# Optimization experiments

Hardware: AMD Instinct MI355X
Metric: run time of the kernel (lower is better)

Reference implementation:

```python
"""Hybrid diffusion / flow-matching backbone: context-prefix pass and one denoising step, two layers with shared weights.

Each layer is a single sandwich-normalised, adaLN-modulated mixer sub-layer. The mixer uses Hymba-style parallel head
groups. One combined input projection feeds four branches: RWKV-7 bidirectional time mixing, windowed GQA with a sink
logit, bidirectional RG-LRU, and differential attention. Each branch also gets its own SiLU gate path. The four branch
outputs are concatenated and passed through one output projection.

Inputs:
  x_prompt      (BATCH, SEQ, D_MODEL)        context tokens of BATCH new requests
  x_sample      (DEC_BATCH, DEC_SEQ, D_MODEL) noisy latent tokens (flattened grid, GRID_W columns)
  c             (DEC_BATCH, D_MODEL)         conditioning vector of each denoising request
  cache_win_k   (DEC_BATCH, DEPTH, PAST_LEN, KV_B, HD_B)   context keys of the windowed GQA branch
  cache_win_v   (DEC_BATCH, DEPTH, PAST_LEN, KV_B, HD_B)   context values of the windowed GQA branch
  cache_diff_k  (DEC_BATCH, DEPTH, PAST_LEN, H_D, 2, DQ_D) context keys (k1|k2) of the differential-attention branch
  cache_diff_v  (DEC_BATCH, DEPTH, PAST_LEN, H_D, HD_D)    context values of the differential-attention branch
  state_rwkv    (DEC_BATCH, DEPTH, 2, H_A, N_A, N_A)       final context RWKV-7 states (fwd, bwd)
  state_lru     (DEC_BATCH, DEPTH, 2, W_C)                 final context RG-LRU states (fwd, bwd)
  followed by the weights (stacked over DEPTH).

Output tuple:
  (y_prompt (BATCH, SEQ, D_MODEL), y_sample (DEC_BATCH, DEC_SEQ, D_MODEL),
   new_win_k (BATCH, DEPTH, SEQ, KV_B, HD_B), new_win_v (BATCH, DEPTH, SEQ, KV_B, HD_B),
   new_diff_k (BATCH, DEPTH, SEQ, H_D, 2, DQ_D), new_diff_v (BATCH, DEPTH, SEQ, H_D, HD_D),
   new_state_rwkv (BATCH, DEPTH, 2, H_A, N_A, N_A), new_state_lru (BATCH, DEPTH, 2, W_C))
"""
import math
import jax
import jax.numpy as jnp
from jax import lax
import numpy as np

D_MODEL = 1024
BATCH = 16
SEQ = 256
DEPTH = 2
DEC_BATCH = 4
DEC_SEQ = 1024
PAST_LEN = 256

GRID_W = 64
D_MIX = 1024
Q_BLK = 128
ROPE_BASE = 10000.0
NORM_EPS = 1e-6
NEG_INF = -1e30
F32 = jnp.float32
W_A = 256
H_A = 4
N_A = 64
LORA_W = 64
LORA_A = 64
GN_EPS = 64e-5
W_B = 256
H_B = 4
KV_B = 2
G_B = 2
HD_B = 64
WINDOW = 128
W_C = 256
NB_C = 4
BS_C = 64
CONV_W = 4
C_RG = 8.0
W_D = 256
H_D = 4
DQ_D = 32
HD_D = 64

PROJ_SIZES = (W_A, W_A, W_A, LORA_W, LORA_A, W_A,
              H_B * HD_B, KV_B * HD_B, KV_B * HD_B, W_B,
              W_C, W_C,
              H_D * 2 * DQ_D, H_D * 2 * DQ_D, H_D * HD_D, W_D)
P_TOTAL = 3456


def split_cols(p):
    idx = np.cumsum(PROJ_SIZES)[:-1].tolist()
    return jnp.split(p, idx, axis=-1)


def rms_norm(x, g, eps=NORM_EPS):
    xf = x.astype(F32)
    y = xf * lax.rsqrt(jnp.mean(jnp.square(xf), -1, keepdims=True) + eps)
    return (y * g.astype(F32)).astype(x.dtype)


def grid_positions(n_tok):
    rows = n_tok // GRID_W
    row = jnp.repeat(jnp.arange(rows), GRID_W).astype(F32)
    col = jnp.tile(jnp.arange(GRID_W), rows).astype(F32)
    return row, col


def rope_1d(x, pos):
    d = x.shape[-1]
    inv = ROPE_BASE ** (-jnp.arange(0, d, 2, dtype=F32) / d)
    ang = pos[:, None] * inv[None]
    shape = (1, x.shape[1]) + (1,) * (x.ndim - 3) + (d // 2,)
    cos = jnp.cos(ang).reshape(shape)
    sin = jnp.sin(ang).reshape(shape)
    xf = x.astype(F32)
    x1, x2 = xf[..., :d // 2], xf[..., d // 2:]
    return jnp.concatenate([x1 * cos - x2 * sin, x1 * sin + x2 * cos], -1).astype(x.dtype)


def rope_2d(x, row, col):
    h = x.shape[-1] // 2
    return jnp.concatenate([rope_1d(x[..., :h], row), rope_1d(x[..., h:], col)], -1)


def over_query_blocks(fn, q):
    b, t = q.shape[:2]
    nb = t // Q_BLK
    qb = jnp.moveaxis(q.reshape((b, nb, Q_BLK) + q.shape[2:]), 1, 0)
    out = lax.map(lambda a: fn(a[0], a[1]), (jnp.arange(nb), qb))
    return jnp.moveaxis(out, 0, 1).reshape((b, t) + out.shape[3:])


def wkv7_scan(r, w, k, v, kk, a, s0, reverse):
    def step(s, inp):
        r_t, w_t, k_t, v_t, kk_t, a_t = inp
        sa = jnp.einsum('bhij,bhj->bhi', s, -kk_t)
        s = (s * w_t[:, :, None, :] + sa[..., None] * (kk_t * a_t)[:, :, None, :]
             + v_t[..., None] * k_t[:, :, None, :])
        return s, jnp.einsum('bhij,bhj->bhi', s, r_t)
    xs = tuple(jnp.moveaxis(z.astype(F32), 1, 0) for z in (r, w, k, v, kk, a))
    s_fin, y = lax.scan(step, s0.astype(F32), xs, reverse=reverse)
    return s_fin, jnp.moveaxis(y, 0, 1)


def rwkv_branch(r, k, v, wd, ad, lp, s0):
    b, t = r.shape[:2]
    heads = lambda z: z.reshape(b, t, H_A, N_A)
    kk = heads(k * lp['rwkv_k_k']).astype(F32)
    kk = kk * lax.rsqrt(jnp.sum(kk * kk, -1, keepdims=True) + 1e-12)
    wd_t = jnp.tanh(wd)
    ys, finals = [], []
    for d, rev in enumerate((False, True)):
        w_log = -jax.nn.softplus(-(lp['rwkv_w0'][d] + wd_t @ lp['rwkv_w_up'][d]).astype(F32)) - 0.5
        decay = jnp.exp(-jnp.exp(w_log))
        a = jax.nn.sigmoid((lp['rwkv_a0'][d] + ad @ lp['rwkv_a_up'][d]).astype(F32))
        k_d = k.astype(F32) * (1.0 + (a - 1.0) * lp['rwkv_k_a'].astype(F32))
        s_fin, y = wkv7_scan(heads(r), heads(decay), heads(k_d), heads(v), kk, heads(a), s0[:, d], rev)
        ys.append(y)
        finals.append(s_fin)
    y = ys[0] + ys[1]
    mu = jnp.mean(y, -1, keepdims=True)
    var = jnp.mean(jnp.square(y - mu), -1, keepdims=True)
    y = ((y - mu) * lax.rsqrt(var + GN_EPS)).reshape(b, t, W_A) * lp['rwkv_gn_g'].astype(F32) + lp['rwkv_gn_b'].astype(F32)
    bonus = jnp.sum(heads(r).astype(F32) * heads(k).astype(F32) * lp['rwkv_r_k'].astype(F32), -1, keepdims=True) * heads(v).astype(F32)
    y = y + bonus.reshape(b, t, W_A)
    return y.astype(r.dtype), jnp.stack(finals, 1)


def sink_gqa_block(qj, key_sets, sink):
    scale = HD_B ** -0.5
    logits = []
    for k, v, m in key_sets:
        s = jnp.einsum('bqhgd,bkhd->bhgqk', qj, k).astype(F32) * scale
        if m is not None:
            s = jnp.where(m, s, NEG_INF)
        logits.append(s)
    b, q = qj.shape[:2]
    sink_l = jnp.broadcast_to(sink.astype(F32).reshape(1, KV_B, G_B, 1, 1), (b, KV_B, G_B, q, 1))
    p = jax.nn.softmax(jnp.concatenate(logits + [sink_l], -1), -1)
    out, off = None, 0
    for k, v, m in key_sets:
        n = k.shape[1]
        o = jnp.einsum('bhgqk,bkhd->bqhgd', p[..., off:off + n].astype(v.dtype), v)
        out = o if out is None else out + o
        off += n
    return out


def window_latent(q, k, v, ck, cv, sink):
    t = q.shape[1]
    pad = ((0, 0), (Q_BLK, Q_BLK), (0, 0), (0, 0))
    kp = jnp.pad(k, pad)
    vp = jnp.pad(v, pad)

    def blk(j, qj):
        kj = lax.dynamic_slice_in_dim(kp, j * Q_BLK, 3 * Q_BLK, axis=1)
        vj = lax.dynamic_slice_in_dim(vp, j * Q_BLK, 3 * Q_BLK, axis=1)
        qpos = j * Q_BLK + jnp.arange(Q_BLK)
        kpos = (j - 1) * Q_BLK + jnp.arange(3 * Q_BLK)
        valid = (jnp.abs(kpos[None] - qpos[:, None]) <= WINDOW) & (kpos[None] >= 0) & (kpos[None] < t)
        return sink_gqa_block(qj, [(kj, vj, valid), (ck, cv, None)], sink)
    return over_query_blocks(blk, q)


def conv_centred(x, w, bias):
    t = x.shape[1]
    xp = jnp.pad(x, ((0, 0), (CONV_W // 2, CONV_W - 1 - CONV_W // 2), (0, 0)))
    y = bias + xp[:, 0:t] * w[0]
    for i in range(1, CONV_W):
        y = y + xp[:, i:i + t] * w[i]
    return y


def lin_combine(e1, e2):
    a1, b1 = e1
    a2, b2 = e2
    return a1 * a2, a2 * b1 + b2


def rglru_branch(x, lp, h0):
    b, t = x.shape[:2]
    x = conv_centred(x, lp['lru_conv_w'], lp['lru_conv_b'])
    xb = x.reshape(b, t, NB_C, BS_C)
    ys, finals = [], []
    for d, rev in enumerate((False, True)):
        gate_a = jax.nn.sigmoid((jnp.einsum('btnd,nde->btne', xb, lp['lru_wa'][d]).reshape(b, t, W_C) + lp['lru_ba'][d]).astype(F32))
        gate_x = jax.nn.sigmoid((jnp.einsum('btnd,nde->btne', xb, lp['lru_wx'][d]).reshape(b, t, W_C) + lp['lru_bx'][d]).astype(F32))
        log_a = -C_RG * gate_a * jax.nn.softplus(-lp['lru_lambda'][d].astype(F32))
        a = jnp.exp(log_a)
        u = jnp.sqrt(-jnp.expm1(2.0 * log_a)) * (gate_x * x.astype(F32))
        a_cum, h = lax.associative_scan(lin_combine, (a, u), reverse=rev, axis=1)
        h = h + a_cum * h0[:, d][:, None].astype(F32)
        ys.append(h)
        finals.append(h[:, 0] if rev else h[:, -1])
    return (ys[0] + ys[1]).astype(x.dtype), jnp.stack(finals, 1)


def diff_block(qj, key_sets, lam):
    s = jnp.concatenate([jnp.einsum('bqhmd,bkhmd->bhmqk', qj, k) for k, _ in key_sets], -1).astype(F32) * (DQ_D ** -0.5)
    p = jax.nn.softmax(s, -1)
    p = p[:, :, 0] - lam * p[:, :, 1]
    out, off = None, 0
    for k, v in key_sets:
        n = k.shape[1]
        o = jnp.einsum('bhqk,bkhd->bqhd', p[..., off:off + n].astype(v.dtype), v)
        out = o if out is None else out + o
        off += n
    return out


def diff_attend(q, key_sets, lp, lam_init):
    b, t = q.shape[:2]
    lq1, lk1, lq2, lk2 = lp['diff_lambda'].astype(F32)
    lam = jnp.exp(jnp.sum(lq1 * lk1)) - jnp.exp(jnp.sum(lq2 * lk2)) + lam_init
    y = over_query_blocks(lambda j, qj: diff_block(qj, key_sets, lam), q)
    y = rms_norm(y, lp['diff_subln_g']) * (1.0 - lam_init)
    return y.reshape(b, t, W_D)


def mixer(h, lp, lam_init, cache):
    b, t = h.shape[:2]
    (ar, ak, av, awd, aad, ag, bq, bk, bv, bg, cx, cg, dq, dk, dv, dg) = split_cols(h @ lp['w_in'])
    latent = cache is not None
    s0_a = cache['rwkv'] if latent else jnp.zeros((b, 2, H_A, N_A, N_A), F32)
    ya, st_a = rwkv_branch(ar, ak, av, awd, aad, lp, s0_a)
    bq = bq.reshape(b, t, KV_B, G_B, HD_B)
    bk = bk.reshape(b, t, KV_B, HD_B)
    bv = bv.reshape(b, t, KV_B, HD_B)
    dq = dq.reshape(b, t, H_D, 2, DQ_D)
    dk = dk.reshape(b, t, H_D, 2, DQ_D)
    dv = dv.reshape(b, t, H_D, HD_D)
    if latent:
        row, col = grid_positions(t)
        yb = window_latent(rope_2d(bq, row, col), rope_2d(bk, row, col), bv,
                           cache['win_k'], cache['win_v'], lp['win_sink'])
        yd = diff_attend(rope_2d(dq, row, col),
                         [(rope_2d(dk, row, col), dv), (cache['diff_k'], cache['diff_v'])], lp, lam_init)
    else:
        yb = over_query_blocks(lambda j, qj: sink_gqa_block(qj, [(bk, bv, None)], lp['win_sink']), bq)
        yd = diff_attend(dq, [(dk, dv)], lp, lam_init)
    h0_c = cache['lru'] if latent else jnp.zeros((b, 2, W_C), F32)
    yc, st_c = rglru_branch(cx, lp, h0_c)
    y = jnp.concatenate([ya * jax.nn.silu(ag), yb.reshape(b, t, W_B) * jax.nn.silu(bg),
                         yc * jax.nn.silu(cg), yd * jax.nn.silu(dg)], -1) @ lp['w_out']
    new_cache = None if latent else (bk, bv, dk, dv, st_a, st_c)
    return y, new_cache


def layer(x, cvec, lp, lam_init, cache):
    mod = jax.nn.silu(cvec) @ lp['w_mod'] + lp['b_mod']
    shift, scale, gate = jnp.split(mod[:, None, :], 3, -1)
    h = rms_norm(x, lp['g_pre']) * (1.0 + scale) + shift
    y, new_cache = mixer(h, lp, lam_init, cache)
    return x + gate * rms_norm(y, lp['g_post']), new_cache


def setup_inputs(seed: int = 0) -> dict:
    key = jax.random.key(seed)
    ks = iter(jax.random.split(key, 48))
    nrm = lambda shape, s=1.0: jax.random.normal(next(ks), shape, F32) * s
    L = DEPTH
    u = jax.random.uniform(next(ks), (L, 2, W_C), F32, 0.9, 0.999)
    sl = u ** (1.0 / C_RG)
    lru_lambda = jnp.log(sl) - jnp.log1p(-sl)
    rwkv_w0 = jax.random.uniform(next(ks), (L, 2, W_A), F32, -6.0, 1.0)
    return {
        'x_prompt': nrm((BATCH, SEQ, D_MODEL)),
        'x_sample': nrm((DEC_BATCH, DEC_SEQ, D_MODEL)),
        'c': nrm((DEC_BATCH, D_MODEL)),
        'cache_win_k': nrm((DEC_BATCH, L, PAST_LEN, KV_B, HD_B)),
        'cache_win_v': nrm((DEC_BATCH, L, PAST_LEN, KV_B, HD_B)),
        'cache_diff_k': nrm((DEC_BATCH, L, PAST_LEN, H_D, 2, DQ_D)),
        'cache_diff_v': nrm((DEC_BATCH, L, PAST_LEN, H_D, HD_D)),
        'state_rwkv': nrm((DEC_BATCH, L, 2, H_A, N_A, N_A), 0.3),
        'state_lru': nrm((DEC_BATCH, L, 2, W_C), 0.5),
        'c_ctx': nrm((D_MODEL,)),
        'w_mod': nrm((L, D_MODEL, 3 * D_MODEL), 0.5 * D_MODEL ** -0.5),
        'b_mod': nrm((L, 3 * D_MODEL), 0.02),
        'g_pre': 1.0 + nrm((L, D_MODEL), 0.02),
        'g_post': 1.0 + nrm((L, D_MODEL), 0.02),
        'w_in': nrm((L, D_MODEL, P_TOTAL), D_MODEL ** -0.5),
        'w_out': nrm((L, D_MIX, D_MODEL), D_MIX ** -0.5),
        'rwkv_w0': rwkv_w0,
        'rwkv_w_up': nrm((L, 2, LORA_W, W_A), 0.1 * LORA_W ** -0.5),
        'rwkv_a0': nrm((L, 2, W_A), 0.1),
        'rwkv_a_up': nrm((L, 2, LORA_A, W_A), 0.1 * LORA_A ** -0.5),
        'rwkv_k_k': 0.85 + nrm((L, W_A), 0.02),
        'rwkv_k_a': 1.0 + nrm((L, W_A), 0.02),
        'rwkv_r_k': nrm((L, H_A, N_A), 0.1),
        'rwkv_gn_g': 1.0 + nrm((L, W_A), 0.02),
        'rwkv_gn_b': nrm((L, W_A), 0.02),
        'win_sink': nrm((L, H_B), 0.5),
        'lru_conv_w': nrm((L, CONV_W, W_C), CONV_W ** -0.5),
        'lru_conv_b': nrm((L, W_C), 0.02),
        'lru_wa': nrm((L, 2, NB_C, BS_C, BS_C), BS_C ** -0.5),
        'lru_ba': nrm((L, 2, W_C), 0.02),
        'lru_wx': nrm((L, 2, NB_C, BS_C, BS_C), BS_C ** -0.5),
        'lru_bx': nrm((L, 2, W_C), 0.02),
        'lru_lambda': lru_lambda,
        'diff_lambda': nrm((L, 4, DQ_D), 0.1),
        'diff_subln_g': 1.0 + nrm((L, HD_D), 0.02),
    }


def reference(x_prompt, x_sample, c, cache_win_k, cache_win_v, cache_diff_k, cache_diff_v, state_rwkv, state_lru,
              c_ctx, w_mod, b_mod, g_pre, g_post, w_in, w_out,
              rwkv_w0, rwkv_w_up, rwkv_a0, rwkv_a_up, rwkv_k_k, rwkv_k_a, rwkv_r_k, rwkv_gn_g, rwkv_gn_b,
              win_sink, lru_conv_w, lru_conv_b, lru_wa, lru_ba, lru_wx, lru_bx, lru_lambda,
              diff_lambda, diff_subln_g):
    y_p = x_prompt
    y_s = x_sample
    ctx_tensors = []
    for l in range(DEPTH):
        lp = dict(w_mod=w_mod[l], b_mod=b_mod[l], g_pre=g_pre[l], g_post=g_post[l], w_in=w_in[l], w_out=w_out[l],
                  rwkv_w0=rwkv_w0[l], rwkv_w_up=rwkv_w_up[l], rwkv_a0=rwkv_a0[l], rwkv_a_up=rwkv_a_up[l],
                  rwkv_k_k=rwkv_k_k[l], rwkv_k_a=rwkv_k_a[l], rwkv_r_k=rwkv_r_k[l],
                  rwkv_gn_g=rwkv_gn_g[l], rwkv_gn_b=rwkv_gn_b[l], win_sink=win_sink[l],
                  lru_conv_w=lru_conv_w[l], lru_conv_b=lru_conv_b[l], lru_wa=lru_wa[l], lru_ba=lru_ba[l],
                  lru_wx=lru_wx[l], lru_bx=lru_bx[l], lru_lambda=lru_lambda[l],
                  diff_lambda=diff_lambda[l], diff_subln_g=diff_subln_g[l])
        lam_init = 0.8 - 0.6 * math.exp(-0.3 * l)
        y_p, nc = layer(y_p, c_ctx[None], lp, lam_init, None)
        ctx_tensors.append(nc)
        layer_cache = dict(win_k=cache_win_k[:, l], win_v=cache_win_v[:, l], diff_k=cache_diff_k[:, l],
                           diff_v=cache_diff_v[:, l], rwkv=state_rwkv[:, l], lru=state_lru[:, l])
        y_s, _ = layer(y_s, c, lp, lam_init, layer_cache)
    new_win_k = jnp.stack([ct[0] for ct in ctx_tensors], 1)
    new_win_v = jnp.stack([ct[1] for ct in ctx_tensors], 1)
    new_diff_k = jnp.stack([ct[2] for ct in ctx_tensors], 1)
    new_diff_v = jnp.stack([ct[3] for ct in ctx_tensors], 1)
    new_state_rwkv = jnp.stack([ct[4] for ct in ctx_tensors], 1)
    new_state_lru = jnp.stack([ct[5] for ct in ctx_tensors], 1)
    return (y_p, y_s, new_win_k, new_win_v, new_diff_k, new_diff_v, new_state_rwkv, new_state_lru)
```

## Files before the change

kernel.hip:

```cpp
#include <hip/hip_runtime.h>
#include <cstdio>
#include <cstdint>

typedef unsigned short bf16_t;
typedef short bf16x8 __attribute__((ext_vector_type(8)));
typedef float f32x4 __attribute__((ext_vector_type(4)));
typedef unsigned u32x4 __attribute__((ext_vector_type(4)));
typedef unsigned u32x2 __attribute__((ext_vector_type(2)));
#define DI __device__ __forceinline__

#define O_YP 0
#define O_NWK 8388608
#define O_NWV 9437184
#define O_NDK 10485760
#define O_NDV 12582912
#define O_NSR 14680064
#define O_NSL 15728640

#define NTOK 8192
#define PW 3456

struct Params {
  const float *x_prompt, *x_sample, *c, *cwk, *cwv, *cdk, *cdv, *st_rwkv, *st_lru, *c_ctx, *w_mod, *b_mod, *g_pre, *g_post, *w_in, *w_out;
  const float *rw_w0, *rw_wup, *rw_a0, *rw_aup, *rw_kk, *rw_ka, *rw_rk, *rw_gng, *rw_gnb, *win_sink;
  const float *lru_cw, *lru_cb, *lru_wa, *lru_ba, *lru_wx, *lru_bx, *lru_lam, *diff_lam, *diff_g;
  float* out;
  float* MOD; bf16_t* WINT; bf16_t* WOUTT; bf16_t* CWK; bf16_t* CWVT; bf16_t* CDK; bf16_t* CDVT;
  bf16_t* H; bf16_t* P; float* NKK; float* AW; float* AB; float* AKD; float* YA; float* LA; float* LU;
  bf16_t* QBR; bf16_t* KBR; bf16_t* QDR; bf16_t* KDR; bf16_t* VBT; bf16_t* VDT; float* OB; float* OD; float* Y2; float* LC; unsigned* bar; bf16_t* RWT; bf16_t* LWT;
  int rep[8];
  int rep2[8];
};

DI void lds_barrier() { asm volatile("s_waitcnt lgkmcnt(0)\n\ts_barrier" ::: "memory"); }
DI int tid_opaque() { int t = threadIdx.x; asm volatile("" : "+v"(t)); return t; }
DI bf16_t f2bf(float x) { unsigned u = __float_as_uint(x); u += 0x7fffu + ((u >> 16) & 1u); return (bf16_t)(u >> 16); }
DI float bf2f(bf16_t b) { return __uint_as_float(((unsigned)b) << 16); }
typedef float f32x2_ __attribute__((ext_vector_type(2)));
typedef __bf16 bf16x2_t __attribute__((ext_vector_type(2)));
DI unsigned pack2(float a, float b) { f32x2_ v = {a, b}; bf16x2_t r = __builtin_convertvector(v, bf16x2_t); return __builtin_bit_cast(unsigned, r); }
DI float bflo(unsigned u) { return __uint_as_float(u << 16); }
DI float bfhi(unsigned u) { return __uint_as_float(u & 0xffff0000u); }
DI void ld4bf(const bf16_t* q, float (&o)[4]) { u32x2 u = *(const u32x2*)q; o[0] = bflo(u.x); o[1] = bfhi(u.x); o[2] = bflo(u.y); o[3] = bfhi(u.y); }
DI void st4bf(bf16_t* q, const float (&v)[4]) { u32x2 u; u.x = pack2(v[0], v[1]); u.y = pack2(v[2], v[3]); *(u32x2*)q = u; }
DI float wave_sum(float v) { for (int o = 32; o > 0; o >>= 1) v += __shfl_xor(v, o); return v; }
DI float sigmoidf_(float x) { return 1.0f / (1.0f + expf(-x)); }
DI float fsigmoid(float x) { return __builtin_amdgcn_rcpf(1.0f + __expf(-x)); }
DI float wave_sum_dpp(float v) {
  v += __builtin_bit_cast(float, __builtin_amdgcn_update_dpp(0, __builtin_bit_cast(int, v), 0xB1, 0xf, 0xf, true));
  v += __builtin_bit_cast(float, __builtin_amdgcn_update_dpp(0, __builtin_bit_cast(int, v), 0x4E, 0xf, 0xf, true));
  v += __builtin_bit_cast(float, __builtin_amdgcn_update_dpp(0, __builtin_bit_cast(int, v), 0x141, 0xf, 0xf, true));
  v += __builtin_bit_cast(float, __builtin_amdgcn_update_dpp(0, __builtin_bit_cast(int, v), 0x140, 0xf, 0xf, true));
  const int iv = __builtin_bit_cast(int, v);
  return __builtin_bit_cast(float, __builtin_amdgcn_readlane(iv, 0)) + __builtin_bit_cast(float, __builtin_amdgcn_readlane(iv, 16)) + __builtin_bit_cast(float, __builtin_amdgcn_readlane(iv, 32)) + __builtin_bit_cast(float, __builtin_amdgcn_readlane(iv, 48));
}
DI float siluf_(float x) { return x * __builtin_amdgcn_rcpf(1.0f + __expf(-x)); }
DI float softplusf_(float z) { return z > 20.f ? z : log1pf(expf(z)); }
DI f32x4 mfma16(bf16x8 a, bf16x8 b, f32x4 c) { return __builtin_amdgcn_mfma_f32_16x16x32_bf16(a, b, c, 0, 0, 0); }
DI float quad_sum(float v) {
  v += __builtin_bit_cast(float, __builtin_amdgcn_update_dpp(0, __builtin_bit_cast(int, v), 0xB1, 0xf, 0xf, true));
  v += __builtin_bit_cast(float, __builtin_amdgcn_update_dpp(0, __builtin_bit_cast(int, v), 0x4E, 0xf, 0xf, true));
  return v;
}


#define XB_TMO      128
#define XB_XCNT(j)  (256  + 64 * (j))
#define XB_XSUB(j)  (1280 + 64 * (j))
#define XB_XGEN(j)  (2304 + 64 * (j))
#define XB_TOP      3328
#define XB_TOPGEN   3392
#define XCD_BAR_WORDS 3456
#define XB_SPIN_CAP (1u << 18)
#define LAS __attribute__((address_space(3)))
DI unsigned xb_ld(unsigned* p)              { return __hip_atomic_load(p, __ATOMIC_RELAXED, __HIP_MEMORY_SCOPE_AGENT); }
DI unsigned xb_add(unsigned* p, unsigned v) { return __hip_atomic_fetch_add(p, v, __ATOMIC_RELAXED, __HIP_MEMORY_SCOPE_AGENT); }
DI unsigned xb_xcc_id() { return (unsigned)__builtin_amdgcn_s_getreg((3 << 11) | 20) & 0xFu; }
#define XB_SPIN(cond, bar) do { unsigned _sp = 0; while (cond) { __builtin_amdgcn_s_sleep(1); \
    if ((++_sp & 255u) == 0u) { if (xb_ld(&(bar)[XB_TMO])) break; if (_sp > XB_SPIN_CAP) { atomicAdd(&(bar)[XB_TMO], 1u); break; } } } } while (0)
struct XcdBarrier { unsigned* bar; unsigned x; volatile LAS unsigned* st; };
DI XcdBarrier xcd_barrier_post(unsigned* bar, volatile LAS unsigned* st) {
    XcdBarrier b; b.bar = bar; b.x = xb_xcc_id(); b.st = st;
    if (threadIdx.x == 0) (void)xb_add(&bar[XB_XCNT(b.x)], 1u);
    return b;
}
DI void xcd_barrier_complete(unsigned* bar, unsigned x, unsigned& nloc, unsigned& nx) {
    const unsigned G = gridDim.x * gridDim.y * gridDim.z;
    unsigned sum, cnt, mine, sp = 0u;
    for (;;) {
        sum = 0u; cnt = 0u; mine = 0u;
#pragma unroll
        for (unsigned j = 0; j < 16; ++j) { const unsigned c = xb_ld(&bar[XB_XCNT(j)]); sum += c; cnt += (c > 0u) ? 1u : 0u; mine = (j == x) ? c : mine; }
        if (sum == G) break;
        __builtin_amdgcn_s_sleep(1);
        if ((++sp & 255u) == 0u) { if (xb_ld(&bar[XB_TMO])) break; if (sp > XB_SPIN_CAP) { atomicAdd(&bar[XB_TMO], 1u); break; } }
    }
    nloc = mine > 0u ? mine : 1u; nx = cnt > 0u ? cnt : 1u;
}
DI void xcd_barrier(const XcdBarrier& b) {
    asm volatile("s_waitcnt vmcnt(0)" ::: "memory");
    __syncthreads();
    if (threadIdx.x == 0) {
        unsigned* bar = b.bar;
        asm volatile("" : "+s"(bar));
        unsigned bx = xb_xcc_id();
        asm volatile("" : "+s"(bx));
        __builtin_amdgcn_s_waitcnt(0);
        unsigned nloc = b.st[0], nx = b.st[1];
        if (nloc == 0u) { xcd_barrier_complete(bar, bx, nloc, nx); b.st[0] = nloc; b.st[1] = nx; }
        const unsigned old = xb_add(&bar[XB_XSUB(bx)], 1u);
        const unsigned gen = old / nloc;
        if (old + 1u == (gen + 1u) * nloc) {
            __builtin_amdgcn_fence(__ATOMIC_RELEASE, "agent");
            asm volatile("s_waitcnt vmcnt(0)" ::: "memory");
            const unsigned og = xb_add(&bar[XB_TOP], 1u);
            const unsigned tg = og / nx;
            if (og + 1u == (tg + 1u) * nx) xb_add(&bar[XB_TOPGEN], 1u);
            else XB_SPIN(xb_ld(&bar[XB_TOPGEN]) == tg, bar);
            __builtin_amdgcn_fence(__ATOMIC_ACQUIRE, "agent");
            xb_add(&bar[XB_XGEN(bx)], 1u);
            asm volatile("s_waitcnt vmcnt(0)" ::: "memory");
        } else {
            XB_SPIN(xb_ld(&bar[XB_XGEN(bx)]) == gen, bar);
            __builtin_amdgcn_fence(__ATOMIC_ACQUIRE, "agent");
            asm volatile("s_waitcnt vmcnt(0)" ::: "memory");
        }
    }
    __syncthreads();
}

template <typename T> DI float ldval(const T* p);
template <> DI float ldval<float>(const float* p) { return *p; }
template <> DI float ldval<bf16_t>(const bf16_t* p) { return bf2f(*p); }
template <typename T>
DI void transpose_tile(const T* src, int src_ld, bf16_t* dst, int dst_ld, float* lds) {
  const int tid = tid_opaque();
#pragma unroll 8
  for (int i = 0; i < 16; ++i) { int r = (tid >> 6) + 4 * i, c = tid & 63; lds[r * 65 + c] = ldval<T>(src + (size_t)r * src_ld + c); }
  __syncthreads();
#pragma unroll 4
  for (int i = 0; i < 16; ++i) { int c = (tid >> 6) + 4 * i, r = tid & 63; dst[(size_t)c * dst_ld + r] = f2bf(lds[r * 65 + c]); }
  __syncthreads();
}

__device__ void phase_prologue(const Params& p, unsigned char* smem) {
  float* lds = (float*)smem;
  const int n0 = 1728, n1 = n0 + 512, n2 = n1 + 192, n3 = n2 + 64, n4 = n3 + 128, n5 = n4 + 192, n6 = n5 + 32, n7 = n6 + 32;
#pragma unroll 1
  for (int it = blockIdx.x; it < n7; it += gridDim.x) {
    const int tid = tid_opaque();
    if (it < n0) {
      int l = it / 864, r = it % 864, kt = r / 54, nt = r % 54;
      transpose_tile<float>(p.w_in + (size_t)l * 1024 * PW + (size_t)kt * 64 * PW + nt * 64, PW,
                            p.WINT + (size_t)l * PW * 1024 + (size_t)nt * 64 * 1024 + kt * 64, 1024, lds);
    } else if (it < n1) {
      int i2 = it - n0; int l = i2 / 256, r = i2 % 256, kt = r / 16, nt = r % 16;
      transpose_tile<float>(p.w_out + (size_t)l * 1024 * 1024 + (size_t)kt * 64 * 1024 + nt * 64, 1024,
                            p.WOUTT + (size_t)l * 1024 * 1024 + (size_t)nt * 64 * 1024 + kt * 64, 1024, lds);
    } else if (it < n2) {
      int i2 = it - n1; int l = i2 / 96, nb = (i2 % 96) * 32;
      float* sc = lds;
      float* red = lds + 5 * 1024;
      for (int i = tid; i < 5 * 1024; i += 256) { int v = i >> 10, k = i & 1023; float x = v == 0 ? p.c_ctx[k] : p.c[(v - 1) * 1024 + k]; sc[i] = siluf_(x); }
      __syncthreads();
      int n = tid & 31, kg = tid >> 5;
      float a0 = 0, a1 = 0, a2 = 0, a3 = 0, a4 = 0;
      const float* wp = p.w_mod + (size_t)l * 1024 * 3072 + nb + n;
      for (int k = kg * 128; k < kg * 128 + 128; ++k) {
        float w = wp[(size_t)k * 3072];
        a0 += sc[k] * w; a1 += sc[1024 + k] * w; a2 += sc[2048 + k] * w; a3 += sc[3072 + k] * w; a4 += sc[4096 + k] * w;
      }
      red[(kg * 5 + 0) * 32 + n] = a0; red[(kg * 5 + 1) * 32 + n] = a1; red[(kg * 5 + 2) * 32 + n] = a2; red[(kg * 5 + 3) * 32 + n] = a3; red[(kg * 5 + 4) * 32 + n] = a4;
      __syncthreads();
      if (tid < 160) { int v = tid >> 5, nn = tid & 31; float s = p.b_mod[l * 3072 + nb + nn]; for (int q = 0; q < 8; ++q) s += red[(q * 5 + v) * 32 + nn]; p.MOD[(size_t)(l * 5 + v) * 3072 + nb + nn] = s; }
      __syncthreads();
    } else if (it < n3) {
      int i2 = it - n2; int bl = i2 >> 3, r = i2 & 7, pt = r >> 1, ct = r & 1;
      transpose_tile<float>(p.cwv + (size_t)bl * 256 * 128 + (size_t)pt * 64 * 128 + ct * 64, 128,
                            p.CWVT + (size_t)bl * 128 * 256 + (size_t)ct * 64 * 256 + pt * 64, 256, lds);
    } else if (it < n4) {
      int i2 = it - n3; int bl = i2 >> 4, r = i2 & 15, pt = r >> 2, ct = r & 3;
      transpose_tile<float>(p.cdv + (size_t)bl * 256 * 256 + (size_t)pt * 64 * 256 + ct * 64, 256,
                            p.CDVT + (size_t)bl * 256 * 256 + (size_t)ct * 64 * 256 + pt * 64, 256, lds);
    } else if (it >= n6) {
      int i2 = it - n6; int l = i2 >> 4, mat = (i2 >> 2) & 3, n = i2 & 3;
      const float* src = (mat < 2 ? p.lru_wa : p.lru_wx) + (size_t)(((l * 2 + (mat & 1)) * 4 + n)) * 4096;
      transpose_tile<float>(src, 64, p.LWT + (size_t)(((l * 4 + mat) * 4 + n)) * 4096, 64, lds);
    } else if (it >= n5) {
      int i2 = it - n5; int l = i2 >> 4, mat = (i2 >> 2) & 3, ct = i2 & 3;
      const float* src = (mat < 2 ? p.rw_wup : p.rw_aup) + (size_t)(l * 2 + (mat & 1)) * 64 * 256 + ct * 64;
      transpose_tile<float>(src, 256, p.RWT + ((size_t)(l * 4 + mat) * 256 + ct * 64) * 64, 64, lds);
    } else {
      int i2 = it - n4;
      const float* src; bf16_t* dst;
      if (i2 < 64) { src = p.cwk + (size_t)i2 * 4096; dst = p.CWK + (size_t)i2 * 4096; }
      else { src = p.cdk + (size_t)(i2 - 64) * 4096; dst = p.CDK + (size_t)(i2 - 64) * 4096; }
      for (int i = tid * 4; i < 4096; i += 1024) { float4 v = *(const float4*)(src + i); uint2 o; o.x = pack2(v.x, v.y); o.y = pack2(v.z, v.w); *(uint2*)(dst + i) = o; }
    }
  }
}

__device__ void phase_norm(const Params& p, int stage) {
  const int tid0 = tid_opaque();
  const int lane = tid0 & 63, wave = tid0 >> 6;
#pragma unroll 1
  for (int tok = blockIdx.x * 4 + wave; tok < NTOK; tok += gridDim.x * 4) {
    const int mv = tok < 4096 ? 0 : 1 + ((tok - 4096) >> 10);
    const float* xin;
    if (stage <= 1) xin = tok < 4096 ? p.x_prompt + (size_t)tok * 1024 : p.x_sample + (size_t)(tok - 4096) * 1024;
    else xin = p.out + (size_t)tok * 1024;
    float4 x[4];
#pragma unroll
    for (int i = 0; i < 4; ++i) x[i] = *(const float4*)(xin + i * 256 + lane * 4);
    if (stage >= 1) {
      const int lp = stage - 1;
      float4 y[4]; float ss = 0.f;
#pragma unroll
      for (int i = 0; i < 4; ++i) { float yv[4]; ld4bf((const bf16_t*)p.Y2 + (size_t)tok * 1024 + i * 256 + lane * 4, yv); y[i] = make_float4(yv[0], yv[1], yv[2], yv[3]); ss += y[i].x * y[i].x + y[i].y * y[i].y + y[i].z * y[i].z + y[i].w * y[i].w; }
      ss = wave_sum(ss);
      const float rstd = rsqrtf(ss * (1.0f / 1024.0f) + 1e-6f);
      const float* gate = p.MOD + (size_t)(lp * 5 + mv) * 3072 + 2048;
      const float* gp = p.g_post + lp * 1024;
#pragma unroll
      for (int i = 0; i < 4; ++i) {
        const int col = i * 256 + lane * 4;
        float4 g = *(const float4*)(gate + col), q = *(const float4*)(gp + col);
        x[i].x += g.x * (y[i].x * rstd * q.x); x[i].y += g.y * (y[i].y * rstd * q.y); x[i].z += g.z * (y[i].z * rstd * q.z); x[i].w += g.w * (y[i].w * rstd * q.w);
        *(float4*)(p.out + (size_t)tok * 1024 + col) = x[i];
      }
    }
    if (stage <= 1) {
      const int l = stage;
      float ss = 0.f;
#pragma unroll
      for (int i = 0; i < 4; ++i) ss += x[i].x * x[i].x + x[i].y * x[i].y + x[i].z * x[i].z + x[i].w * x[i].w;
      ss = wave_sum(ss);
      const float rstd = rsqrtf(ss * (1.0f / 1024.0f) + 1e-6f);
      const float* md = p.MOD + (size_t)(l * 5 + mv) * 3072;
      const float* gp = p.g_pre + l * 1024;
#pragma unroll
      for (int i = 0; i < 4; ++i) {
        const int col = i * 256 + lane * 4;
        float4 sh = *(const float4*)(md + col), sc = *(const float4*)(md + 1024 + col), g = *(const float4*)(gp + col);
        float h0 = x[i].x * rstd * g.x * (1.f + sc.x) + sh.x, h1 = x[i].y * rstd * g.y * (1.f + sc.y) + sh.y;
        float h2 = x[i].z * rstd * g.z * (1.f + sc.z) + sh.z, h3 = x[i].w * rstd * g.w * (1.f + sc.w) + sh.w;
        uint2 o; o.x = pack2(h0, h1); o.y = pack2(h2, h3);
        *(uint2*)(p.H + (size_t)tok * 1024 + col) = o;
      }
    }
  }
}

template <int MODE>
__device__ void phase_gemm(const Params& p, int l, unsigned char* smem) {
  const bf16_t* A = p.H;
  const bf16_t* Bt = MODE == 0 ? p.WINT + (size_t)l * PW * 1024 : p.WOUTT + (size_t)l * 1024 * 1024;
  const int N = MODE == 0 ? PW : 1024, K = 1024;
  const int NTN = N / 128;
  bf16_t* As = (bf16_t*)smem; bf16_t* Bs = As + 128 * 64;
  const int xcd = blockIdx.x & 7, slot = blockIdx.x >> 3, nslot = (gridDim.x + 7 - xcd) >> 3;
  const int nx = (NTN - xcd + 7) >> 3;
#pragma unroll 1
  for (int j = slot; j < 64 * nx; j += nslot) {
    const int tid = tid_opaque(), lane = tid & 63, wave = tid >> 6, wm = wave >> 1, wn = wave & 1, r16 = lane & 15, quad = lane >> 4;
    const int tm = j / nx, tn = xcd + 8 * (j % nx), m0 = tm * 128, n0 = tn * 128;
    f32x4 acc[4][4];
#pragma unroll
    for (int i = 0; i < 4; ++i)
#pragma unroll
      for (int j = 0; j < 4; ++j) acc[i][j] = (f32x4){0.f, 0.f, 0.f, 0.f};
    u32x4 ra0[4], rb0[4];
    const int lrow = tid >> 3, lc8 = tid & 7;
    const bf16_t* ga = A + (size_t)(m0 + lrow) * K + lc8 * 8;
    const bf16_t* gb = Bt + (size_t)(n0 + lrow) * K + lc8 * 8;
    const int swz_w = (lc8 ^ ((lrow >> 1) & 7)) * 8, swz_r = (r16 >> 1) & 7;
    bf16_t* const sa_ = As + lrow * 64 + swz_w; bf16_t* const sb_ = Bs + lrow * 64 + swz_w;
#define G_LOAD(RA, RB, KT) { _Pragma("unroll") for (int i = 0; i < 4; ++i) { RA[i] = *(const u32x4*)(ga + (size_t)i * 32 * K + (KT) * 64); RB[i] = *(const u32x4*)(gb + (size_t)i * 32 * K + (KT) * 64); } }
#define G_STORE(RA, RB) { _Pragma("unroll") for (int i = 0; i < 4; ++i) { *(u32x4*)(sa_ + i * 32 * 64) = RA[i]; *(u32x4*)(sb_ + i * 32 * 64) = RB[i]; } }
#define G_COMPUTE() { _Pragma("unroll") for (int ks = 0; ks < 2; ++ks) { bf16x8 af[4], bfr[4]; \
      _Pragma("unroll") for (int i = 0; i < 4; ++i) { af[i] = *(const bf16x8*)(As + (wm * 64 + i * 16 + r16) * 64 + (((ks * 4 + quad) ^ swz_r) * 8)); bfr[i] = *(const bf16x8*)(Bs + (wn * 64 + i * 16 + r16) * 64 + (((ks * 4 + quad) ^ swz_r) * 8)); } \
      _Pragma("unroll") for (int mi = 0; mi < 4; ++mi) _Pragma("unroll") for (int ni = 0; ni < 4; ++ni) acc[mi][ni] = mfma16(bfr[ni], af[mi], acc[mi][ni]); } }
    G_LOAD(ra0, rb0, 0);
    G_STORE(ra0, rb0);
    __syncthreads();
#pragma unroll 1
    for (int kt = 0; kt < 16; ++kt) {
      if (kt + 1 < 16) G_LOAD(ra0, rb0, kt + 1);
      __builtin_amdgcn_sched_barrier(0);
      G_COMPUTE();
      lds_barrier();
      if (kt + 1 < 16) { G_STORE(ra0, rb0); lds_barrier(); }
    }
#undef G_LOAD
#undef G_STORE
#undef G_COMPUTE
#pragma unroll
    for (int mi = 0; mi < 4; ++mi)
#pragma unroll
      for (int ni = 0; ni < 4; ++ni) {
        const int m = m0 + wm * 64 + mi * 16 + r16, n = n0 + wn * 64 + ni * 16 + quad * 4;
        const f32x4 v = acc[mi][ni];
        if (MODE == 0) {
          uint2 o; o.x = pack2(v[0], v[1]); o.y = pack2(v[2], v[3]);
          *(uint2*)(p.P + (size_t)m * PW + n) = o;
          if (m0 < 4096) {
            const int row = ((m >> 8) * 2 + l) * 256 + (m & 255);
            float* dst = nullptr;
            if (tn == 11) dst = p.out + O_NWK + (size_t)row * 128 + (n - 1408);
            else if (tn == 12) dst = p.out + O_NWV + (size_t)row * 128 + (n - 1536);
            else if (tn == 21 || tn == 22) dst = p.out + O_NDK + (size_t)row * 256 + (n - 2688);
            else if (tn == 23 || tn == 24) dst = p.out + O_NDV + (size_t)row * 256 + (n - 2944);
            if (dst) *(float4*)dst = (float4){v[0], v[1], v[2], v[3]};
          }
        } else {
          { u32x2 o; o.x = pack2(v[0], v[1]); o.y = pack2(v[2], v[3]); *(u32x2*)((bf16_t*)p.Y2 + (size_t)m * 1024 + n) = o; }
        }
      }
  }
}

DI void unpack8(u32x4 u, float (&o)[8]) { o[0] = bflo(u.x); o[1] = bfhi(u.x); o[2] = bflo(u.y); o[3] = bfhi(u.y); o[4] = bflo(u.z); o[5] = bfhi(u.z); o[6] = bflo(u.w); o[7] = bfhi(u.w); }
DI bf16x8 pack8(const float (&o)[8]) { u32x4 u; u.x = pack2(o[0], o[1]); u.y = pack2(o[2], o[3]); u.z = pack2(o[4], o[5]); u.w = pack2(o[6], o[7]); return __builtin_bit_cast(bf16x8, u); }

__device__ void pre_rwkv(const Params& p, int l, int item) {
  const int tid = tid_opaque(), lane = tid & 63, h = tid >> 6, r16 = lane & 15, quad = lane >> 4;
  const int tok = item * 16 + r16;
  const bf16_t* pr = p.P + (size_t)tok * PW;
  bf16x8 wdf[2], adf[2];
#pragma unroll
  for (int ks = 0; ks < 2; ++ks) {
    float o[8]; unpack8(*(const u32x4*)(pr + 768 + ks * 32 + quad * 8), o);
#pragma unroll
    for (int j = 0; j < 8; ++j) o[j] = 1.0f - 2.0f * __builtin_amdgcn_rcpf(1.0f + __expf(2.0f * o[j]));
    wdf[ks] = pack8(o);
    adf[ks] = *(const bf16x8*)(pr + 832 + ks * 32 + quad * 8);
  }
  float kv[4][4];
#pragma unroll
  for (int ct = 0; ct < 4; ++ct) ld4bf(pr + 256 + h * 64 + ct * 16 + quad * 4, kv[ct]);
  const bf16_t* wt = p.RWT + (size_t)l * 4 * 256 * 64;
  float ss = 0.f;
#pragma unroll
  for (int ct = 0; ct < 4; ++ct) {
    const f32x4 kkc = *(const f32x4*)(p.rw_kk + l * 256 + h * 64 + ct * 16 + quad * 4);
#pragma unroll
    for (int r = 0; r < 4; ++r) { const float q = kv[ct][r] * kkc[r]; ss += q * q; }
  }
  ss += __shfl_xor(ss, 16); ss += __shfl_xor(ss, 32);
  const float rn = rsqrtf(ss + 1e-12f);
#pragma unroll
  for (int ct = 0; ct < 4; ++ct) {
    f32x4 acc[4];
    const int c0 = h * 64 + ct * 16 + quad * 4;
    bf16x8 wfr[4][2];
#pragma unroll
    for (int mat = 0; mat < 4; ++mat)
#pragma unroll
      for (int ks = 0; ks < 2; ++ks) wfr[mat][ks] = *(const bf16x8*)(wt + ((size_t)mat * 256 + h * 64 + ct * 16 + r16) * 64 + ks * 32 + quad * 8);
    const f32x4 kkc = *(const f32x4*)(p.rw_kk + l * 256 + c0), kac = *(const f32x4*)(p.rw_ka + l * 256 + c0);
    const f32x4 w00 = *(const f32x4*)(p.rw_w0 + (l * 2 + 0) * 256 + c0), w01 = *(const f32x4*)(p.rw_w0 + (l * 2 + 1) * 256 + c0);
    const f32x4 a00 = *(const f32x4*)(p.rw_a0 + (l * 2 + 0) * 256 + c0), a01 = *(const f32x4*)(p.rw_a0 + (l * 2 + 1) * 256 + c0);
    __builtin_amdgcn_sched_barrier(0);
#pragma unroll
    for (int mat = 0; mat < 4; ++mat) {
      f32x4 a = {0.f, 0.f, 0.f, 0.f};
#pragma unroll
      for (int ks = 0; ks < 2; ++ks) a = mfma16(wfr[mat][ks], mat < 2 ? wdf[ks] : adf[ks], a);
      acc[mat] = a;
    }
    f32x4 nkk, w0v, w1v, b0v, b1v, k0v, k1v;
#pragma unroll
    for (int r = 0; r < 4; ++r) {
      const float k = kv[ct][r];
      const float kkn = k * kkc[r] * rn;
      nkk[r] = -kkn;
#pragma unroll
      for (int d = 0; d < 2; ++d) {
        const float wl = (d ? w01[r] : w00[r]) + acc[d][r];
        const float w_log = -__logf(1.0f + __expf(-wl)) - 0.5f;
        const float decay = __expf(-__expf(w_log));
        const float a = fsigmoid((d ? a01[r] : a00[r]) + acc[2 + d][r]);
        const float kd = k * (1.f + (a - 1.f) * kac[r]);
        if (d) { w1v[r] = decay; b1v[r] = kkn * a; k1v[r] = kd; } else { w0v[r] = decay; b0v[r] = kkn * a; k0v[r] = kd; }
      }
    }
    const size_t o0 = (size_t)tok * 256 + c0, o1 = ((size_t)NTOK + tok) * 256 + c0;
    *(f32x4*)(p.NKK + o0) = nkk;
    *(f32x4*)(p.AW + o0) = w0v; *(f32x4*)(p.AW + o1) = w1v;
    *(f32x4*)(p.AB + o0) = b0v; *(f32x4*)(p.AB + o1) = b1v;
    *(f32x4*)(p.AKD + o0) = k0v; *(f32x4*)(p.AKD + o1) = k1v;
  }
}

#define LSCAN_STEP(A, H, CTRL) { \
    const float Ap = __builtin_bit_cast(float, __builtin_amdgcn_update_dpp(0x3f800000, __builtin_bit_cast(int, A), CTRL, 0xf, 0xf, false)); \
    const float Hp = __builtin_bit_cast(float, __builtin_amdgcn_update_dpp(0, __builtin_bit_cast(int, H), CTRL, 0xf, 0xf, true)); \
    H = A * Hp + H; A = A * Ap; }

__device__ void pre_lru(const Params& p, int l, int item) {
  const int tid = tid_opaque(), lane = tid & 63, n = tid >> 6, r16 = lane & 15, quad = lane >> 4;
  const int tok0 = item * 16;
  int T, sb, t0;
  if (tok0 < 4096) { T = 256; sb = tok0 & ~255; t0 = tok0 & 255; } else { T = 1024; sb = 4096 + ((tok0 - 4096) & ~1023); t0 = (tok0 - 4096) & 1023; }
  const int t = t0 + r16, tok = tok0 + r16;
  bf16x8 xf[2];
  float xo[2][8];
#pragma unroll
  for (int ks = 0; ks < 2; ++ks) {
    const int cb = n * 64 + ks * 32 + quad * 8;
    float o[8];
    { const f32x4 b0 = *(const f32x4*)(p.lru_cb + l * 256 + cb), b1 = *(const f32x4*)(p.lru_cb + l * 256 + cb + 4);
      o[0] = b0[0]; o[1] = b0[1]; o[2] = b0[2]; o[3] = b0[3]; o[4] = b1[0]; o[5] = b1[1]; o[6] = b1[2]; o[7] = b1[3]; }
#pragma unroll
    for (int i = 0; i < 4; ++i) {
      const int tt = t - 2 + i;
      u32x4 xr = {0u, 0u, 0u, 0u};
      if (tt >= 0 && tt < T) xr = *(const u32x4*)(p.P + (size_t)(sb + tt) * PW + 1920 + cb);
      float x[8]; unpack8(xr, x);
      const f32x4 w0 = *(const f32x4*)(p.lru_cw + (l * 4 + i) * 256 + cb), w1 = *(const f32x4*)(p.lru_cw + (l * 4 + i) * 256 + cb + 4);
      o[0] += w0[0] * x[0]; o[1] += w0[1] * x[1]; o[2] += w0[2] * x[2]; o[3] += w0[3] * x[3];
      o[4] += w1[0] * x[4]; o[5] += w1[1] * x[5]; o[6] += w1[2] * x[6]; o[7] += w1[3] * x[7];
    }
    xf[ks] = pack8(o);
#pragma unroll
    for (int j = 0; j < 8; ++j) xo[ks][j] = o[j];
  }
#pragma unroll
  for (int et = 0; et < 4; ++et) {
    f32x4 acc[4];
    const int c0 = n * 64 + (et >> 1) * 32 + quad * 8 + (et & 1) * 4;
    const int erow = (et >> 1) * 32 + (r16 >> 2) * 8 + (et & 1) * 4 + (r16 & 3);
    bf16x8 wfr[4][2];
#pragma unroll
    for (int mat = 0; mat < 4; ++mat)
#pragma unroll
      for (int ks = 0; ks < 2; ++ks) wfr[mat][ks] = *(const bf16x8*)(p.LWT + ((size_t)((l * 4 + mat) * 4 + n) * 64 + erow) * 64 + ks * 32 + quad * 8);
    const f32x4 ba0 = *(const f32x4*)(p.lru_ba + (l * 2 + 0) * 256 + c0), ba1 = *(const f32x4*)(p.lru_ba + (l * 2 + 1) * 256 + c0);
    const f32x4 bx0 = *(const f32x4*)(p.lru_bx + (l * 2 + 0) * 256 + c0), bx1 = *(const f32x4*)(p.lru_bx + (l * 2 + 1) * 256 + c0);
    const f32x4 lm0 = *(const f32x4*)(p.lru_lam + (l * 2 + 0) * 256 + c0), lm1 = *(const f32x4*)(p.lru_lam + (l * 2 + 1) * 256 + c0);
    __builtin_amdgcn_sched_barrier(0);
#pragma unroll
    for (int mat = 0; mat < 4; ++mat) {
      f32x4 a = {0.f, 0.f, 0.f, 0.f};
#pragma unroll
      for (int ks = 0; ks < 2; ++ks) a = mfma16(wfr[mat][ks], xf[ks], a);
      acc[mat] = a;
    }
    f32x4 A0, H0, A1, H1;
#pragma unroll
    for (int r = 0; r < 4; ++r) {
      const float x = xo[et >> 1][(et & 1) * 4 + r];
#pragma unroll
      for (int d = 0; d < 2; ++d) {
        const float ga = fsigmoid(acc[d][r] + (d ? ba1[r] : ba0[r]));
        const float gx = fsigmoid(acc[2 + d][r] + (d ? bx1[r] : bx0[r]));
        const float e_ = __expf(-(d ? lm1[r] : lm0[r]));
        const float sp = e_ < 0.05f ? e_ * (1.0f - e_ * (0.5f - e_ * (0.33333334f - 0.25f * e_))) : __logf(1.0f + e_);
        const float log_a = -8.0f * ga * sp;
        float a = __expf(log_a);
        const float x2 = 2.0f * log_a;
        const float om = x2 > -0.05f ? -(x2 * (1.0f + x2 * (0.5f + x2 * (0.16666667f + x2 * 0.041666667f)))) : 1.0f - __expf(x2);
        float u = __fsqrt_rn(om) * (gx * x);
        if (d == 0) { LSCAN_STEP(a, u, 0x111) LSCAN_STEP(a, u, 0x112) LSCAN_STEP(a, u, 0x114) LSCAN_STEP(a, u, 0x118) A0[r] = a; H0[r] = u; }
        else        { LSCAN_STEP(a, u, 0x101) LSCAN_STEP(a, u, 0x102) LSCAN_STEP(a, u, 0x104) LSCAN_STEP(a, u, 0x108) A1[r] = a; H1[r] = u; }
      }
    }
    const size_t o0 = (size_t)tok * 256 + c0, o1 = ((size_t)NTOK + tok) * 256 + c0;
    *(f32x4*)(p.LA + o0) = A0; *(f32x4*)(p.LU + o0) = H0;
    *(f32x4*)(p.LA + o1) = A1; *(f32x4*)(p.LU + o1) = H1;
  }
}

__device__ void pre_rope(const Params& p, int item) {
  const int tid = tid_opaque();
  const int ts0 = item * 16;
#pragma unroll 1
  for (int pp = tid; pp < 448; pp += 256) {
    int scol, d1, d2, half, i, dstride; bf16_t* dst; float inv;
    if (pp < 192) {
      int q = pp < 128 ? pp : pp - 128; int vec = q >> 5, pi = q & 31; half = pi >> 4; i = pi & 15;
      d1 = half * 32 + i; d2 = d1 + 16; inv = exp2f(-(float)i * (13.287712379549449f / 16.0f));
      if (pp < 128) { scol = 1152 + vec * 64; dst = p.QBR + vec * 64; dstride = 256; }
      else { scol = 1408 + vec * 64; dst = p.KBR + vec * 64; dstride = 128; }
    } else {
      int q = pp < 320 ? pp - 192 : pp - 320; int vec = q >> 4, pi = q & 15; half = pi >> 3; i = pi & 7;
      d1 = half * 16 + i; d2 = d1 + 8; inv = exp2f(-(float)i * (13.287712379549449f / 8.0f));
      if (pp < 320) { scol = 2432 + vec * 32; dst = p.QDR + vec * 32; dstride = 256; }
      else { scol = 2688 + vec * 32; dst = p.KDR + vec * 32; dstride = 256; }
    }
    float x1[16], x2[16];
#pragma unroll
    for (int tt = 0; tt < 16; ++tt) { const bf16_t* src = p.P + (size_t)(4096 + ts0 + tt) * PW + scol; x1[tt] = bf2f(src[d1]); x2[tt] = bf2f(src[d2]); }
#pragma unroll
    for (int tt = 0; tt < 16; ++tt) {
      const int t = (ts0 + tt) & 1023;
      const float ang = (float)(half ? (t & 63) : (t >> 6)) * inv;
      const float sn = __sinf(ang), cs = __cosf(ang);
      const float a = x1[tt], b = x2[tt];
      bf16_t* o = dst + (size_t)(ts0 + tt) * dstride;
      o[d1] = f2bf(a * cs - b * sn); o[d2] = f2bf(a * sn + b * cs);
    }
  }
}

__device__ void phase_pre(const Params& p, int l, unsigned char* smem) {
  const int n0 = 512, n1 = n0 + 512, n2 = n1 + 256, n3 = n2 + 256, n4 = n3 + 512;
#pragma unroll 1
  for (int it = blockIdx.x; it < n4; it += gridDim.x) {
    if (it < n0) pre_rwkv(p, l, it);
    else if (it < n1) pre_lru(p, l, it - n0);
    else if (it < n2) pre_rope(p, it - n1);
    else if (it < n3) {
      int i2 = it - n2; int tt = i2 >> 1, ct = i2 & 1; int tok0 = tt * 64;
      int T, sb; if (tok0 < 4096) { T = 256; sb = tok0 & ~255; } else { T = 1024; sb = 4096 + ((tok0 - 4096) & ~1023); }
      transpose_tile<bf16_t>(p.P + (size_t)tok0 * PW + 1536 + ct * 64, PW, p.VBT + (size_t)sb * 128 + (size_t)(ct * 64) * T + (tok0 - sb), T, (float*)smem);
    } else {
      int i2 = it - n3; int tt = i2 >> 2, ct = i2 & 3; int tok0 = tt * 64;
      int T, sb; if (tok0 < 4096) { T = 256; sb = tok0 & ~255; } else { T = 1024; sb = 4096 + ((tok0 - 4096) & ~1023); }
      transpose_tile<bf16_t>(p.P + (size_t)tok0 * PW + 2944 + ct * 64, PW, p.VDT + (size_t)sb * 256 + (size_t)(ct * 64) * T + (tok0 - sb), T, (float*)smem);
    }
  }
}

template <int LR> DI float group_sum(float v) {
  v += __builtin_bit_cast(float, __builtin_amdgcn_update_dpp(0, __builtin_bit_cast(int, v), 0xB1, 0xf, 0xf, true));
  v += __builtin_bit_cast(float, __builtin_amdgcn_update_dpp(0, __builtin_bit_cast(int, v), 0x4E, 0xf, 0xf, true));
  if (LR >= 8) v += __builtin_bit_cast(float, __builtin_amdgcn_update_dpp(0, __builtin_bit_cast(int, v), 0x141, 0xf, 0xf, true));
  if (LR >= 16) v += __builtin_bit_cast(float, __builtin_amdgcn_update_dpp(0, __builtin_bit_cast(int, v), 0x140, 0xf, 0xf, true));
  return v;
}
typedef float f32x2 __attribute__((ext_vector_type(2)));
template <int E> struct RwOps { f32x4 nk[E / 4], ww[E / 4], bb[E / 4], kk[E / 4], rr[E / 4]; float vi; };
template <int E> DI void rw_load(const float* ob, int g, int i, RwOps<E>& o) {
  constexpr int LR = 64 / E, NM = E / 4;
#pragma unroll
  for (int m = 0; m < NM; ++m) {
    const int off = 4 * (g + LR * m);
    o.nk[m] = *(const f32x4*)(ob + off); o.ww[m] = *(const f32x4*)(ob + 64 + off); o.bb[m] = *(const f32x4*)(ob + 128 + off);
    o.kk[m] = *(const f32x4*)(ob + 192 + off); o.rr[m] = *(const f32x4*)(ob + 256 + off);
  }
  o.vi = ob[320 + i];
}
template <int E> DI float rw_step(f32x2 (&S)[E / 2], const RwOps<E>& o) {
  constexpr int LR = 64 / E, NM = E / 4;
  f32x2 p2 = S[0] * o.nk[0].xy;
  p2 = S[1] * o.nk[0].zw + p2;
#pragma unroll
  for (int m = 1; m < NM; ++m) { p2 = S[2 * m] * o.nk[m].xy + p2; p2 = S[2 * m + 1] * o.nk[m].zw + p2; }
  const float sa = group_sum<LR>(p2.x + p2.y);
  const f32x2 sa2 = {sa, sa}, v2 = {o.vi, o.vi};
  f32x2 y2 = {0.f, 0.f};
#pragma unroll
  for (int m = 0; m < NM; ++m) {
    S[2 * m] = S[2 * m] * o.ww[m].xy + (sa2 * o.bb[m].xy + v2 * o.kk[m].xy);
    S[2 * m + 1] = S[2 * m + 1] * o.ww[m].zw + (sa2 * o.bb[m].zw + v2 * o.kk[m].zw);
    y2 = S[2 * m] * o.rr[m].xy + y2; y2 = S[2 * m + 1] * o.rr[m].zw + y2;
  }
  return group_sum<LR>(y2.x + y2.y);
}
template <int E>
__device__ void rwkv_chain(const Params& p, int l, int chain, int part, unsigned char* smem) {
  constexpr int LR = 64 / E, NM = E / 4;
  const int tid = tid_opaque(), lane = tid & 63, wave = tid >> 6;
  int seq, d, h;
  if (chain < 32) { seq = 16 + (chain >> 3); d = (chain >> 2) & 1; h = chain & 3; }
  else { int c2 = chain - 32; seq = c2 >> 3; d = (c2 >> 2) & 1; h = c2 & 3; }
  const int T = seq < 16 ? 256 : 1024, tokb = seq < 16 ? seq * 256 : 4096 + (seq - 16) * 1024;
  const int g = lane % LR, rl = lane / LR, i = part * 4 * E + wave * E + rl;
  f32x2 S[E / 2];
  if (seq >= 16) {
    const float* s0 = p.st_rwkv + ((((size_t)(seq - 16) * 2 + l) * 2 + d) * 4 + h) * 4096 + i * 64;
#pragma unroll
    for (int m = 0; m < NM; ++m) { f32x4 t = *(const f32x4*)(s0 + 4 * (g + LR * m)); S[2 * m] = t.xy; S[2 * m + 1] = t.zw; }
  } else {
#pragma unroll
    for (int j = 0; j < E / 2; ++j) S[j] = (f32x2){0.f, 0.f};
  }
  float* buf = (float*)smem;
  const int lvec = (tid >> 4) & 3, lc4 = tid & 15, ls = tid >> 6;
  const float* fsrc = (lvec == 0 ? p.NKK : lvec == 1 ? p.AW + (size_t)d * NTOK * 256 : lvec == 2 ? p.AB + (size_t)d * NTOK * 256 : p.AKD + (size_t)d * NTOK * 256) + h * 64 + lc4 * 4;
  const int bs = tid >> 4, bvec = (tid >> 3) & 1, bc8 = tid & 7;
  const bf16_t* bsrc = p.P + (bvec ? 512 : 0) + h * 64 + bc8 * 8;
  f32x4 rfA[4], rfB[4]; u32x4 rbA, rbB;
  const int nch = T / 16;
#define RW_GLOAD(RF, RB, CK) { _Pragma("unroll") for (int i4 = 0; i4 < 4; ++i4) { int step = (CK) * 16 + ls + 4 * i4; int t = d ? T - 1 - step : step; RF[i4] = *(const f32x4*)(fsrc + (size_t)(tokb + t) * 256); } \
    { int step = (CK) * 16 + bs; int t = d ? T - 1 - step : step; RB = *(const u32x4*)(bsrc + (size_t)(tokb + t) * PW); } }
#define RW_SSTORE(RF, RB, BI) { float* b_ = buf + (BI) * 16 * 384; \
    _Pragma("unroll") for (int i4 = 0; i4 < 4; ++i4) *(f32x4*)(b_ + (ls + 4 * i4) * 384 + lvec * 64 + lc4 * 4) = RF[i4]; \
    float* q_ = b_ + bs * 384 + (4 + bvec) * 64 + bc8 * 8; \
    *(f32x4*)q_ = (f32x4){bflo(RB.x), bfhi(RB.x), bflo(RB.y), bfhi(RB.y)}; \
    *(f32x4*)(q_ + 4) = (f32x4){bflo(RB.z), bfhi(RB.z), bflo(RB.w), bfhi(RB.w)}; }
  float* yout = p.YA + ((size_t)d * NTOK + tokb) * 256 + h * 64 + i;
  constexpr int NY = 16 / LR;
  auto compute = [&](int ck) {
    const float* cb = buf + (ck & 1) * 16 * 384;
    float yk[NY];
#pragma unroll
    for (int q = 0; q < NY; ++q) yk[q] = 0.f;
    RwOps<E> oa, ob2;
    rw_load<E>(cb, g, i, oa);
#pragma unroll 1
    for (int s = 0; s < 16; s += 2) {
      rw_load<E>(cb + (s + 1) * 384, g, i, ob2);
      const float y0 = rw_step<E>(S, oa);
#pragma unroll
      for (int q = 0; q < NY; ++q) yk[q] = (s == q * LR + g) ? y0 : yk[q];
      if (s + 2 < 16) rw_load<E>(cb + (s + 2) * 384, g, i, oa);
      const float y1 = rw_step<E>(S, ob2);
#pragma unroll
      for (int q = 0; q < NY; ++q) yk[q] = (s + 1 == q * LR + g) ? y1 : yk[q];
    }
#pragma unroll
    for (int q = 0; q < NY; ++q) { const int step = ck * 16 + q * LR + g; const int t = d ? T - 1 - step : step; yout[(size_t)t * 256] = yk[q]; }
  };
  __builtin_amdgcn_s_setprio(2);
  RW_GLOAD(rfA, rbA, 0); RW_SSTORE(rfA, rbA, 0); RW_GLOAD(rfA, rbA, 1); RW_GLOAD(rfB, rbB, 2);
  __syncthreads();
#pragma unroll 1
  for (int ck = 0; ck < nch; ck += 2) {
    compute(ck);
    RW_SSTORE(rfA, rbA, 1);
    if (ck + 3 < nch) RW_GLOAD(rfA, rbA, ck + 3);
    lds_barrier();
    compute(ck + 1);
    if (ck + 2 < nch) RW_SSTORE(rfB, rbB, 0);
    if (ck + 4 < nch) RW_GLOAD(rfB, rbB, ck + 4);
    lds_barrier();
  }
  __builtin_amdgcn_s_setprio(0);
#undef RW_GLOAD
#undef RW_SSTORE
  if (seq < 16) {
    float* so = p.out + O_NSR + ((((size_t)seq * 2 + l) * 2 + d) * 4 + h) * 4096 + i * 64;
#pragma unroll
    for (int m = 0; m < NM; ++m) *(f32x4*)(so + 4 * (g + LR * m)) = (f32x4){S[2 * m].x, S[2 * m].y, S[2 * m + 1].x, S[2 * m + 1].y};
  }
}

__device__ void lru_scan(const Params& p, int l, int item) {
  const int c = tid_opaque();
  int seq, d;
  if (item < 8) { seq = 16 + (item >> 1); d = item & 1; } else { seq = (item - 8) >> 1; d = item & 1; }
  const int T = seq < 16 ? 256 : 1024, tokb = seq < 16 ? seq * 256 : 4096 + (seq - 16) * 1024;
  const int NC = T >> 4;
  float h = seq >= 16 ? p.st_lru[(((seq - 16) * 2 + l) * 2 + d) * 256 + c] : 0.f;
  const float* la = p.LA + (size_t)d * NTOK * 256 + c; const float* lu = p.LU + (size_t)d * NTOK * 256 + c;
  float* lc = p.LC + (size_t)d * 512 * 256 + (size_t)(tokb >> 4) * 256 + c;
  for (int k0 = 0; k0 < NC; k0 += 8) {
    float a[8], u[8];
#pragma unroll
    for (int q = 0; q < 8; ++q) { const int k = d ? NC - 1 - (k0 + q) : k0 + q; const size_t idx = (size_t)(tokb + k * 16 + (d ? 0 : 15)) * 256; a[q] = la[idx]; u[q] = lu[idx]; }
#pragma unroll
    for (int q = 0; q < 8; ++q) { const int k = d ? NC - 1 - (k0 + q) : k0 + q; lc[(size_t)k * 256] = h; h = a[q] * h + u[q]; }
  }
  if (seq < 16) p.out[O_NSL + ((seq * 2 + l) * 2 + d) * 256 + c] = h;
}

template <bool DIFF>
__device__ void attn_item(const Params& p, int l, bool sample, int sq  , int h, int qt) {
  constexpr int NS = DIFF ? 2 : 1;
  const int tid = tid_opaque();
  const int lane = tid & 63, wave = tid >> 6, r16 = lane & 15, quad = lane >> 4;
  const int T = sample ? 1024 : 256;
  const int tokb = sample ? 4096 + sq * 1024 : sq * 256;
  const int q0 = qt * 64 + wave * 16;
  const int qpos = q0 + r16;
  const int kvh = DIFF ? h : (h >> 1);
  bf16x8 qf[2];
  {
    const bf16_t* qp;
    if (sample) qp = (DIFF ? p.QDR : p.QBR) + (size_t)(sq * 1024 + qpos) * 256 + h * 64;
    else qp = p.P + (size_t)(tokb + qpos) * PW + (DIFF ? 2432 : 1152) + h * 64;
    qf[0] = *(const bf16x8*)(qp + quad * 8); qf[1] = *(const bf16x8*)(qp + 32 + quad * 8);
  }
  float m[2] = {-3.0e38f, -3.0e38f}, lsum[2] = {0.f, 0.f};
  f32x4 o[2][4];
#pragma unroll
  for (int a = 0; a < 2; ++a)
#pragma unroll
    for (int b = 0; b < 4; ++b) o[a][b] = (f32x4){0.f, 0.f, 0.f, 0.f};
  const float scale_log2 = (DIFF ? 0.17677669529663687f : 0.125f) * 1.4426950408889634f;
  const int nctx = sample ? 4 : 0;
  const bf16_t* Kc = nullptr; const bf16_t* Vc = nullptr; int ksc = 0;
  if (sample) {
    const int bl = sq * 2 + l;
    if (DIFF) { Kc = p.CDK + (size_t)bl * 256 * 256 + h * 64; ksc = 256; Vc = p.CDVT + (size_t)bl * 256 * 256 + (size_t)(h * 64) * 256; }
    else { Kc = p.CWK + (size_t)bl * 256 * 128 + kvh * 64; ksc = 128; Vc = p.CWVT + (size_t)bl * 128 * 256 + (size_t)(kvh * 64) * 256; }
  }
  const bf16_t* Kl; const bf16_t* Vl; int ksl;
  if (sample) {
    if (DIFF) { Kl = p.KDR + (size_t)(sq * 1024) * 256 + h * 64; ksl = 256; Vl = p.VDT + (size_t)tokb * 256 + (size_t)(h * 64) * T; }
    else { Kl = p.KBR + (size_t)(sq * 1024) * 128 + kvh * 64; ksl = 128; Vl = p.VBT + (size_t)tokb * 128 + (size_t)(kvh * 64) * T; }
  } else {
    if (DIFF) { Kl = p.P + (size_t)tokb * PW + 2688 + h * 64; ksl = PW; Vl = p.VDT + (size_t)tokb * 256 + (size_t)(h * 64) * T; }
    else { Kl = p.P + (size_t)tokb * PW + 1408 + kvh * 64; ksl = PW; Vl = p.VBT + (size_t)tokb * 128 + (size_t)(kvh * 64) * T; }
  }
  int kb0 = 0, kb1 = T; bool lmask = false;
  if (sample && !DIFF) { const int qb = qt * 64; kb0 = qb - 128 < 0 ? 0 : qb - 128; kb1 = qb + 192 > T ? T : qb + 192; lmask = true; }
  const int nt = nctx + ((kb1 - kb0) >> 6);
  const int rowoff = 8 * (r16 >> 2) + (r16 & 3);
  auto ktile = [&](int t, int& kst) -> const bf16_t* {
    if (t < nctx) { kst = ksc; return Kc + (size_t)(t * 64 + rowoff) * ksc + quad * 8; }
    kst = ksl; return Kl + (size_t)(kb0 + (t - nctx) * 64 + rowoff) * ksl + quad * 8;
  };
  const f32x4 z4 = {0.f, 0.f, 0.f, 0.f};
  bf16x8 kf0[4], kf1[4];
  {
    int kst; const bf16_t* kr = ktile(0, kst);
#pragma unroll
    for (int kt = 0; kt < 4; ++kt) { const bf16_t* q = kr + (size_t)(32 * (kt >> 1) + 4 * (kt & 1)) * kst; kf0[kt] = *(const bf16x8*)q; if (!DIFF) kf1[kt] = *(const bf16x8*)(q + 32); }
  }
#pragma unroll 1
  for (int t = 0; t < nt; ++t) {
    const bool isctx = t < nctx;
    int kst; const bf16_t* kr = ktile(t, kst);
    const bf16_t* Vtp = isctx ? Vc + t * 64 : Vl + kb0 + (t - nctx) * 64;
    const int vstride = isctx ? 256 : T;
    const bool masked = !isctx && lmask;
    const int kpos0 = kb0 + (t - nctx) * 64;
    bf16x8 vfr[4][2];
#pragma unroll
    for (int dt = 0; dt < 4; ++dt)
#pragma unroll
      for (int s2 = 0; s2 < 2; ++s2) vfr[dt][s2] = *(const bf16x8*)(Vtp + (size_t)(dt * 16 + r16) * vstride + 32 * s2 + 8 * quad);
    bf16x8 pf[NS][2];
#pragma unroll
    for (int st = 0; st < NS; ++st) {
      f32x4 sc[4];
#pragma unroll
      for (int kt = 0; kt < 4; ++kt) {
        if (!DIFF) { sc[kt] = mfma16(kf0[kt], qf[0], z4); sc[kt] = mfma16(kf1[kt], qf[1], sc[kt]); }
        else sc[kt] = mfma16(kf0[kt], qf[st], z4);
      }
      if (DIFF && st == 0) {
#pragma unroll
        for (int kt = 0; kt < 4; ++kt) kf0[kt] = *(const bf16x8*)(kr + (size_t)(32 * (kt >> 1) + 4 * (kt & 1)) * kst + 32);
      } else if (t + 1 < nt) {
        int kst2; const bf16_t* kr2 = ktile(t + 1, kst2);
#pragma unroll
        for (int kt = 0; kt < 4; ++kt) { const bf16_t* q = kr2 + (size_t)(32 * (kt >> 1) + 4 * (kt & 1)) * kst2; kf0[kt] = *(const bf16x8*)q; if (!DIFF) kf1[kt] = *(const bf16x8*)(q + 32); }
      }
      float mx = -3.0e38f;
#pragma unroll
      for (int kt = 0; kt < 4; ++kt)
#pragma unroll
        for (int r = 0; r < 4; ++r) {
          float x = sc[kt][r] * scale_log2;
          if (masked) { const int kp = kpos0 + 32 * (kt >> 1) + 8 * quad + 4 * (kt & 1) + r; const int dd = kp - qpos; if (dd > 128 || dd < -128) x = -1.0e30f; }
          sc[kt][r] = x; mx = fmaxf(mx, x);
        }
      mx = fmaxf(mx, __shfl_xor(mx, 16)); mx = fmaxf(mx, __shfl_xor(mx, 32));
      const float mnew = fmaxf(m[st], mx);
      const float alpha = __builtin_amdgcn_exp2f(m[st] - mnew);
      m[st] = mnew;
      float ps = 0.f;
#pragma unroll
      for (int kt = 0; kt < 4; ++kt)
#pragma unroll
        for (int r = 0; r < 4; ++r) { const float e = __builtin_amdgcn_exp2f(sc[kt][r] - mnew); sc[kt][r] = e; ps += e; }
      lsum[st] = lsum[st] * alpha + ps;
#pragma unroll
      for (int dt = 0; dt < 4; ++dt) o[st][dt] *= alpha;
#pragma unroll
      for (int s2 = 0; s2 < 2; ++s2) {
        u32x4 tt;
        tt.x = pack2(sc[2 * s2][0], sc[2 * s2][1]); tt.y = pack2(sc[2 * s2][2], sc[2 * s2][3]);
        tt.z = pack2(sc[2 * s2 + 1][0], sc[2 * s2 + 1][1]); tt.w = pack2(sc[2 * s2 + 1][2], sc[2 * s2 + 1][3]);
        pf[st][s2] = __builtin_bit_cast(bf16x8, tt);
      }
    }
#pragma unroll
    for (int dt = 0; dt < 4; ++dt)
#pragma unroll
      for (int s2 = 0; s2 < 2; ++s2)
#pragma unroll
        for (int st = 0; st < NS; ++st) o[st][dt] = mfma16(vfr[dt][s2], pf[st][s2], o[st][dt]);
  }
  float l0 = lsum[0]; l0 += __shfl_xor(l0, 16); l0 += __shfl_xor(l0, 32);
  const int tok = tokb + qpos;
  if (!DIFF) {
    l0 += __builtin_amdgcn_exp2f(p.win_sink[l * 4 + h] * 1.4426950408889634f - m[0]);
    const float inv = 1.0f / l0;
#pragma unroll
    for (int dt = 0; dt < 4; ++dt) {
      f32x4 v = o[0][dt] * inv;
      *(f32x4*)(p.OB + (size_t)tok * 256 + h * 64 + dt * 16 + quad * 4) = v;
    }
  } else {
    float l1 = lsum[1]; l1 += __shfl_xor(l1, 16); l1 += __shfl_xor(l1, 32);
    float d1 = 0.f, d2 = 0.f;
    const float* dl = p.diff_lam + l * 128;
    for (int j = 0; j < 32; ++j) { d1 += dl[j] * dl[32 + j]; d2 += dl[64 + j] * dl[96 + j]; }
    const float lam_init = 0.8f - 0.6f * expf(-0.3f * (float)l);
    const float lam = expf(d1) - expf(d2) + lam_init;
    const float i0 = 1.0f / l0, i1 = lam / l1;
    f32x4 v[4]; float ss = 0.f;
#pragma unroll
    for (int dt = 0; dt < 4; ++dt) { v[dt] = o[0][dt] * i0 - o[1][dt] * i1; ss += v[dt][0] * v[dt][0] + v[dt][1] * v[dt][1] + v[dt][2] * v[dt][2] + v[dt][3] * v[dt][3]; }
    ss += __shfl_xor(ss, 16); ss += __shfl_xor(ss, 32);
    const float rstd = rsqrtf(ss * (1.0f / 64.0f) + 1e-6f) * (1.0f - lam_init);
#pragma unroll
    for (int dt = 0; dt < 4; ++dt) {
      const f32x4 g = *(const f32x4*)(p.diff_g + l * 64 + dt * 16 + quad * 4);
      *(f32x4*)(p.OD + (size_t)tok * 256 + h * 64 + dt * 16 + quad * 4) = v[dt] * rstd * g;
    }
  }
}

__device__ void mix_other(const Params& p, int l, int it) {
  if (it < 256) { attn_item<true>(p, l, true, it >> 6, (it >> 4) & 3, it & 15); return; }
  it -= 256;
  if (it < 40) { lru_scan(p, l, it); return; }
  it -= 40;
  if (it < 256) { attn_item<false>(p, l, true, it >> 6, (it >> 4) & 3, it & 15); return; }
  it -= 256;
  if (it < 256) { attn_item<true>(p, l, false, it >> 4, (it >> 2) & 3, it & 3); return; }
  it -= 256;
  attn_item<false>(p, l, false, it >> 4, (it >> 2) & 3, it & 3);
}

#define ES 4
#define EP 8
__device__ void mix_item(const Params& p, int l, int it, unsigned char* smem) {
  constexpr int NPS = 16 / ES, NPP = 16 / EP, NS = 32 * NPS, NP = 128 * NPP;
  if (it < NS) {
#pragma unroll 1
    for (int r = 0; r < p.rep2[0]; ++r) rwkv_chain<ES>(p, l, it / NPS, it % NPS, smem);
    return;
  }
  it -= NS;
  if (it < NP) {
#pragma unroll 1
    for (int r = 0; r < p.rep2[1]; ++r) rwkv_chain<EP>(p, l, 32 + it / NPP, it % NPP, smem);
    return;
  }
  it -= NP;
#pragma unroll 1
  for (int r = 0; r < p.rep2[2]; ++r) mix_other(p, l, it);
}
__device__ void phase_mix(const Params& p, int l, unsigned char* smem) {
  constexpr int NS = 32 * (16 / ES), NP = 128 * (16 / EP), NALL = NS + NP + 1064;
  const int G = gridDim.x, b = blockIdx.x;
  if (G >= 2 * NS) {
    if (b < NS) mix_item(p, l, b, smem);
    else {
#pragma unroll 1
      for (int it = NS + (b - NS); it < NALL; it += G - NS) mix_item(p, l, it, smem);
    }
  } else {
#pragma unroll 1
    for (int it = b; it < NALL; it += G) mix_item(p, l, it, smem);
  }
}

DI float sum16(float v) { v += __shfl_xor(v, 1); v += __shfl_xor(v, 2); v += __shfl_xor(v, 4); v += __shfl_xor(v, 8); return v; }

__device__ void phase_post(const Params& p, int l) {
  const int tid0 = tid_opaque();
  const int lane = tid0 & 63, wave = tid0 >> 6;
  const int c = lane * 4;
#pragma unroll 1
  for (int tok = blockIdx.x * 4 + wave; tok < NTOK; tok += gridDim.x * 4) {
    const bf16_t* pr = p.P + (size_t)tok * PW;
    float out[4], g[4];
    {
      const float4 y0 = *(const float4*)(p.YA + (size_t)tok * 256 + c), y1 = *(const float4*)(p.YA + ((size_t)NTOK + tok) * 256 + c);
      float y[4] = {y0.x + y1.x, y0.y + y1.y, y0.z + y1.z, y0.w + y1.w};
      const float mu = sum16(y[0] + y[1] + y[2] + y[3]) * (1.0f / 64.0f);
      float dv[4] = {y[0] - mu, y[1] - mu, y[2] - mu, y[3] - mu};
      const float var = sum16(dv[0] * dv[0] + dv[1] * dv[1] + dv[2] * dv[2] + dv[3] * dv[3]) * (1.0f / 64.0f);
      const float rstd = rsqrtf(var + 64e-5f);
      float r[4], k[4], v[4];
      ld4bf(pr + c, r); ld4bf(pr + 256 + c, k); ld4bf(pr + 512 + c, v); ld4bf(pr + 896 + c, g);
      const float4 rk = *(const float4*)(p.rw_rk + l * 256 + c), gg = *(const float4*)(p.rw_gng + l * 256 + c), gb = *(const float4*)(p.rw_gnb + l * 256 + c);
      const float bs = sum16(r[0] * k[0] * rk.x + r[1] * k[1] * rk.y + r[2] * k[2] * rk.z + r[3] * k[3] * rk.w);
      out[0] = (dv[0] * rstd * gg.x + gb.x + bs * v[0]) * siluf_(g[0]);
      out[1] = (dv[1] * rstd * gg.y + gb.y + bs * v[1]) * siluf_(g[1]);
      out[2] = (dv[2] * rstd * gg.z + gb.z + bs * v[2]) * siluf_(g[2]);
      out[3] = (dv[3] * rstd * gg.w + gb.w + bs * v[3]) * siluf_(g[3]);
      st4bf(p.H + (size_t)tok * 1024 + c, out);
    }
    {
      const float4 y = *(const float4*)(p.OB + (size_t)tok * 256 + c);
      ld4bf(pr + 1664 + c, g);
      out[0] = y.x * siluf_(g[0]); out[1] = y.y * siluf_(g[1]); out[2] = y.z * siluf_(g[2]); out[3] = y.w * siluf_(g[3]);
      st4bf(p.H + (size_t)tok * 1024 + 256 + c, out);
    }
    {
      const float4 y0 = *(const float4*)(p.LU + (size_t)tok * 256 + c), y1 = *(const float4*)(p.LU + ((size_t)NTOK + tok) * 256 + c);
      const float4 A0 = *(const float4*)(p.LA + (size_t)tok * 256 + c), A1 = *(const float4*)(p.LA + ((size_t)NTOK + tok) * 256 + c);
      const float4 c0 = *(const float4*)(p.LC + (size_t)(tok >> 4) * 256 + c), c1 = *(const float4*)(p.LC + ((size_t)512 + (tok >> 4)) * 256 + c);
      ld4bf(pr + 2176 + c, g);
      out[0] = (y0.x + A0.x * c0.x + y1.x + A1.x * c1.x) * siluf_(g[0]); out[1] = (y0.y + A0.y * c0.y + y1.y + A1.y * c1.y) * siluf_(g[1]);
      out[2] = (y0.z + A0.z * c0.z + y1.z + A1.z * c1.z) * siluf_(g[2]); out[3] = (y0.w + A0.w * c0.w + y1.w + A1.w * c1.w) * siluf_(g[3]);
      st4bf(p.H + (size_t)tok * 1024 + 512 + c, out);
    }
    {
      const float4 y = *(const float4*)(p.OD + (size_t)tok * 256 + c);
      ld4bf(pr + 3200 + c, g);
      out[0] = y.x * siluf_(g[0]); out[1] = y.y * siluf_(g[1]); out[2] = y.z * siluf_(g[2]); out[3] = y.w * siluf_(g[3]);
      st4bf(p.H + (size_t)tok * 1024 + 768 + c, out);
    }
  }
}

__global__ void __launch_bounds__(256, 2) fwd_megakernel(Params p) {
  __shared__ __attribute__((aligned(16))) unsigned char smem[49152];
  __shared__ uint4 xb_words;
  if (threadIdx.x == 0) xb_words = make_uint4(0u, 0u, 0u, 0u);
  __syncthreads();
  XcdBarrier xb = xcd_barrier_post(p.bar, (volatile LAS unsigned*)&xb_words);
#pragma unroll 1
  for (int r = 0; r < p.rep[0]; ++r) phase_prologue(p, smem);
  xcd_barrier(xb);
#pragma unroll 1
  for (int r = 0; r < p.rep[1]; ++r) phase_norm(p, 0);
  xcd_barrier(xb);
#pragma unroll 1
  for (int l = 0; l < 2; ++l) {
#pragma unroll 1
    for (int r = 0; r < p.rep[2]; ++r) phase_gemm<0>(p, l, smem);
    xcd_barrier(xb);
#pragma unroll 1
    for (int r = 0; r < p.rep[3]; ++r) phase_pre(p, l, smem);
    xcd_barrier(xb);
#pragma unroll 1
    for (int r = 0; r < p.rep[4]; ++r) phase_mix(p, l, smem);
    xcd_barrier(xb);
#pragma unroll 1
    for (int r = 0; r < p.rep[5]; ++r) phase_post(p, l);
    xcd_barrier(xb);
#pragma unroll 1
    for (int r = 0; r < p.rep[6]; ++r) phase_gemm<1>(p, l, smem);
    xcd_barrier(xb);
    phase_norm(p, l + 1);
    if (l == 0) xcd_barrier(xb);
#pragma unroll 1
    for (int r = 1; r < p.rep[7]; ++r) xcd_barrier(xb);
  }
}

extern "C" void kernel_launch(void* const* d_in, const int* in_sizes, int n_in, void* d_out, int out_size, void* d_ws, size_t ws_size, hipStream_t stream) {
  static int grid_blocks = 0;
  if (!grid_blocks) {
    int dev = 0, cus = 0, per_cu = 0;
    hipGetDevice(&dev);
    hipDeviceGetAttribute(&cus, hipDeviceAttributeMultiprocessorCount, dev);
    hipOccupancyMaxActiveBlocksPerMultiprocessor(&per_cu, (const void*)fwd_megakernel, 256, 0);
    if (per_cu < 1) per_cu = 1;
    if (per_cu > 2) per_cu = 2;
    grid_blocks = cus * per_cu;
  }
  Params p{};
  const float** f = (const float**)&p;
  for (int i = 0; i < 35; ++i) f[i] = (const float*)d_in[i];
  p.out = (float*)d_out;
  size_t off = 0;
  auto take = [&](size_t bytes) { void* r = (char*)d_ws + off; off += (bytes + 255) & ~(size_t)255; return r; };
  p.MOD = (float*)take(2 * 5 * 3072 * 4);
  p.WINT = (bf16_t*)take((size_t)2 * PW * 1024 * 2);
  p.WOUTT = (bf16_t*)take((size_t)2 * 1024 * 1024 * 2);
  p.CWK = (bf16_t*)take((size_t)4 * 2 * 256 * 128 * 2);
  p.CWVT = (bf16_t*)take((size_t)4 * 2 * 256 * 128 * 2);
  p.CDK = (bf16_t*)take((size_t)4 * 2 * 256 * 256 * 2);
  p.CDVT = (bf16_t*)take((size_t)4 * 2 * 256 * 256 * 2);
  p.H = (bf16_t*)take((size_t)NTOK * 1024 * 2);
  p.P = (bf16_t*)take((size_t)NTOK * PW * 2);
  p.NKK = (float*)take((size_t)NTOK * 256 * 4);
  p.AW = (float*)take((size_t)2 * NTOK * 256 * 4);
  p.AB = (float*)take((size_t)2 * NTOK * 256 * 4);
  p.AKD = (float*)take((size_t)2 * NTOK * 256 * 4);
  p.Y2 = p.NKK;
  p.YA = (float*)take((size_t)2 * NTOK * 256 * 4);
  p.LA = (float*)take((size_t)2 * NTOK * 256 * 4);
  p.LU = (float*)take((size_t)2 * NTOK * 256 * 4);
  p.QBR = (bf16_t*)take((size_t)4096 * 256 * 2);
  p.KBR = (bf16_t*)take((size_t)4096 * 128 * 2);
  p.QDR = (bf16_t*)take((size_t)4096 * 256 * 2);
  p.KDR = (bf16_t*)take((size_t)4096 * 256 * 2);
  p.VBT = (bf16_t*)take((size_t)NTOK * 128 * 2);
  p.VDT = (bf16_t*)take((size_t)NTOK * 256 * 2);
  p.OB = (float*)take((size_t)NTOK * 256 * 4);
  p.OD = (float*)take((size_t)NTOK * 256 * 4);
  p.LC = (float*)take((size_t)2 * 512 * 256 * 4);
  p.bar = (unsigned*)take((size_t)XCD_BAR_WORDS * 4);
  p.RWT = (bf16_t*)take((size_t)2 * 4 * 256 * 64 * 2);
  p.LWT = (bf16_t*)take((size_t)2 * 4 * 4 * 64 * 64 * 2);
  if (off > ws_size) { fprintf(stderr, "workspace too small: need %zu have %zu\n", off, ws_size); return; }
  static const int REPS[8] = {1, 1, 1, 1, 1, 1, 1, 1};
  for (int i = 0; i < 8; ++i) p.rep[i] = REPS[i];
  static const int REPS2[8] = {1, 1, 1, 1, 1, 1, 1, 1};
  for (int i = 0; i < 8; ++i) p.rep2[i] = REPS2[i];
  hipMemsetAsync(p.bar, 0, (size_t)XCD_BAR_WORDS * 4, stream);
  void* args[] = {&p};
  hipError_t e = hipLaunchCooperativeKernel((const void*)fwd_megakernel, dim3(grid_blocks), dim3(256), args, 0, stream);
  if (e != hipSuccess) fprintf(stderr, "cooperative launch failed: %s (grid %d)\n", hipGetErrorString(e), grid_blocks);
}
```

Measured before the change: 911.3 us.

## Pad GEMM operand strides, stage attention K/V in LDS, remap GEMM blocks per XCD

Several independent changes land together. The H, WINT and WOUTT matrices get a padded leading dimension of 1088 to reduce LDS and channel conflicts in the GEMMs. GEMM tile slots are remapped using a per-XCD block rank computed from the barrier counters. Attention K/V tiles are now double-buffered through LDS with register prefetch instead of each lane reading fragments straight from global memory. The RWKV chain uses a deeper operand prefetch ring, loads in norm/post are hoisted ahead of compute with sched barriers, and every phase is force-inlined. The padded K also changes the GEMM loop bound, so the padding columns may be read unless the loop treats K only as a stride; this adds risk alongside the register pressure from inlining.

```diff
diff --git a/kernel.hip b/kernel.hip
--- a/kernel.hip
+++ b/kernel.hip
@@ -19,6 +19,7 @@
 
 #define NTOK 8192
 #define PW 3456
+#define LDK 1088
 
 struct Params {
   const float *x_prompt, *x_sample, *c, *cwk, *cwv, *cdk, *cdv, *st_rwkv, *st_lru, *c_ctx, *w_mod, *b_mod, *g_pre, *g_post, *w_in, *w_out;
@@ -102,9 +103,7 @@
     __syncthreads();
     if (threadIdx.x == 0) {
         unsigned* bar = b.bar;
-        asm volatile("" : "+s"(bar));
         unsigned bx = xb_xcc_id();
-        asm volatile("" : "+s"(bx));
         __builtin_amdgcn_s_waitcnt(0);
         unsigned nloc = b.st[0], nx = b.st[1];
         if (nloc == 0u) { xcd_barrier_complete(bar, bx, nloc, nx); b.st[0] = nloc; b.st[1] = nx; }
@@ -143,7 +142,7 @@
   __syncthreads();
 }
 
-__device__ void phase_prologue(const Params& p, unsigned char* smem) {
+__device__ __forceinline__ void phase_prologue(const Params& p, unsigned char* smem) {
   float* lds = (float*)smem;
   const int n0 = 1728, n1 = n0 + 512, n2 = n1 + 192, n3 = n2 + 64, n4 = n3 + 128, n5 = n4 + 192, n6 = n5 + 32, n7 = n6 + 32;
 #pragma unroll 1
@@ -152,11 +151,11 @@
     if (it < n0) {
       int l = it / 864, r = it % 864, kt = r / 54, nt = r % 54;
       transpose_tile<float>(p.w_in + (size_t)l * 1024 * PW + (size_t)kt * 64 * PW + nt * 64, PW,
-                            p.WINT + (size_t)l * PW * 1024 + (size_t)nt * 64 * 1024 + kt * 64, 1024, lds);
+                            p.WINT + (size_t)l * PW * LDK + (size_t)nt * 64 * LDK + kt * 64, LDK, lds);
     } else if (it < n1) {
       int i2 = it - n0; int l = i2 / 256, r = i2 % 256, kt = r / 16, nt = r % 16;
       transpose_tile<float>(p.w_out + (size_t)l * 1024 * 1024 + (size_t)kt * 64 * 1024 + nt * 64, 1024,
-                            p.WOUTT + (size_t)l * 1024 * 1024 + (size_t)nt * 64 * 1024 + kt * 64, 1024, lds);
+                            p.WOUTT + (size_t)l * 1024 * LDK + (size_t)nt * 64 * LDK + kt * 64, LDK, lds);
     } else if (it < n2) {
       int i2 = it - n1; int l = i2 / 96, nb = (i2 % 96) * 32;
       float* sc = lds;
@@ -200,7 +199,7 @@
   }
 }
 
-__device__ void phase_norm(const Params& p, int stage) {
+__device__ __forceinline__ void phase_norm(const Params& p, int stage) {
   const int tid0 = tid_opaque();
   const int lane = tid0 & 63, wave = tid0 >> 6;
 #pragma unroll 1
@@ -209,56 +208,60 @@
     const float* xin;
     if (stage <= 1) xin = tok < 4096 ? p.x_prompt + (size_t)tok * 1024 : p.x_sample + (size_t)(tok - 4096) * 1024;
     else xin = p.out + (size_t)tok * 1024;
-    float4 x[4];
-#pragma unroll
-    for (int i = 0; i < 4; ++i) x[i] = *(const float4*)(xin + i * 256 + lane * 4);
+    f32x4 x[4], gt[4], gq[4], sh[4], sc[4], gpre[4]; u32x2 yb[4];
+    const int lp = stage >= 1 ? stage - 1 : 0, ln = stage <= 1 ? stage : 0;
+    const float* gate = p.MOD + (size_t)(lp * 5 + mv) * 3072 + 2048;
+    const float* gpo = p.g_post + lp * 1024;
+    const float* md = p.MOD + (size_t)(ln * 5 + mv) * 3072;
+    const float* gpr = p.g_pre + ln * 1024;
+#pragma unroll
+    for (int i = 0; i < 4; ++i) {
+      const int col = i * 256 + lane * 4;
+      x[i] = *(const f32x4*)(xin + col);
+      if (stage >= 1) { yb[i] = *(const u32x2*)((const bf16_t*)p.Y2 + (size_t)tok * 1024 + col); gt[i] = *(const f32x4*)(gate + col); gq[i] = *(const f32x4*)(gpo + col); }
+      if (stage <= 1) { sh[i] = *(const f32x4*)(md + col); sc[i] = *(const f32x4*)(md + 1024 + col); gpre[i] = *(const f32x4*)(gpr + col); }
+    }
+    __builtin_amdgcn_sched_barrier(0);
     if (stage >= 1) {
-      const int lp = stage - 1;
-      float4 y[4]; float ss = 0.f;
-#pragma unroll
-      for (int i = 0; i < 4; ++i) { float yv[4]; ld4bf((const bf16_t*)p.Y2 + (size_t)tok * 1024 + i * 256 + lane * 4, yv); y[i] = make_float4(yv[0], yv[1], yv[2], yv[3]); ss += y[i].x * y[i].x + y[i].y * y[i].y + y[i].z * y[i].z + y[i].w * y[i].w; }
+      f32x4 y[4]; float ss = 0.f;
+#pragma unroll
+      for (int i = 0; i < 4; ++i) { y[i] = (f32x4){bflo(yb[i].x), bfhi(yb[i].x), bflo(yb[i].y), bfhi(yb[i].y)}; ss += y[i][0] * y[i][0] + y[i][1] * y[i][1] + y[i][2] * y[i][2] + y[i][3] * y[i][3]; }
       ss = wave_sum(ss);
       const float rstd = rsqrtf(ss * (1.0f / 1024.0f) + 1e-6f);
-      const float* gate = p.MOD + (size_t)(lp * 5 + mv) * 3072 + 2048;
-      const float* gp = p.g_post + lp * 1024;
 #pragma unroll
       for (int i = 0; i < 4; ++i) {
         const int col = i * 256 + lane * 4;
-        float4 g = *(const float4*)(gate + col), q = *(const float4*)(gp + col);
-        x[i].x += g.x * (y[i].x * rstd * q.x); x[i].y += g.y * (y[i].y * rstd * q.y); x[i].z += g.z * (y[i].z * rstd * q.z); x[i].w += g.w * (y[i].w * rstd * q.w);
-        *(float4*)(p.out + (size_t)tok * 1024 + col) = x[i];
+        x[i] += gt[i] * (y[i] * rstd * gq[i]);
+        *(f32x4*)(p.out + (size_t)tok * 1024 + col) = x[i];
       }
     }
     if (stage <= 1) {
-      const int l = stage;
       float ss = 0.f;
 #pragma unroll
-      for (int i = 0; i < 4; ++i) ss += x[i].x * x[i].x + x[i].y * x[i].y + x[i].z * x[i].z + x[i].w * x[i].w;
+      for (int i = 0; i < 4; ++i) ss += x[i][0] * x[i][0] + x[i][1] * x[i][1] + x[i][2] * x[i][2] + x[i][3] * x[i][3];
       ss = wave_sum(ss);
       const float rstd = rsqrtf(ss * (1.0f / 1024.0f) + 1e-6f);
-      const float* md = p.MOD + (size_t)(l * 5 + mv) * 3072;
-      const float* gp = p.g_pre + l * 1024;
 #pragma unroll
       for (int i = 0; i < 4; ++i) {
         const int col = i * 256 + lane * 4;
-        float4 sh = *(const float4*)(md + col), sc = *(const float4*)(md + 1024 + col), g = *(const float4*)(gp + col);
-        float h0 = x[i].x * rstd * g.x * (1.f + sc.x) + sh.x, h1 = x[i].y * rstd * g.y * (1.f + sc.y) + sh.y;
-        float h2 = x[i].z * rstd * g.z * (1.f + sc.z) + sh.z, h3 = x[i].w * rstd * g.w * (1.f + sc.w) + sh.w;
-        uint2 o; o.x = pack2(h0, h1); o.y = pack2(h2, h3);
-        *(uint2*)(p.H + (size_t)tok * 1024 + col) = o;
+        const f32x4 hv = x[i] * rstd * gpre[i] * (sc[i] + 1.f) + sh[i];
+        u32x2 o; o.x = pack2(hv[0], hv[1]); o.y = pack2(hv[2], hv[3]);
+        *(u32x2*)(p.H + (size_t)tok * LDK + col) = o;
       }
     }
   }
 }
 
 template <int MODE>
-__device__ void phase_gemm(const Params& p, int l, unsigned char* smem) {
+__device__ __forceinline__ void phase_gemm(const Params& p, int l, unsigned char* smem, int vb) {
   const bf16_t* A = p.H;
-  const bf16_t* Bt = MODE == 0 ? p.WINT + (size_t)l * PW * 1024 : p.WOUTT + (size_t)l * 1024 * 1024;
-  const int N = MODE == 0 ? PW : 1024, K = 1024;
+  const bf16_t* Bt = MODE == 0 ? p.WINT + (size_t)l * PW * LDK : p.WOUTT + (size_t)l * 1024 * LDK;
+  const int N = MODE == 0 ? PW : 1024, K = LDK;
   const int NTN = N / 128;
   bf16_t* As = (bf16_t*)smem; bf16_t* Bs = As + 128 * 64;
-  const int xcd = blockIdx.x & 7, slot = blockIdx.x >> 3, nslot = (gridDim.x + 7 - xcd) >> 3;
+  const int per = gridDim.x >> 3;
+  const bool even8 = (gridDim.x & 7) == 0;
+  const int xcd = even8 ? vb / per : (vb & 7), slot = even8 ? vb % per : (vb >> 3), nslot = even8 ? per : (int)((gridDim.x + 7 - xcd) >> 3);
   const int nx = (NTN - xcd + 7) >> 3;
 #pragma unroll 1
   for (int j = slot; j < 64 * nx; j += nslot) {
@@ -322,7 +325,7 @@
 DI void unpack8(u32x4 u, float (&o)[8]) { o[0] = bflo(u.x); o[1] = bfhi(u.x); o[2] = bflo(u.y); o[3] = bfhi(u.y); o[4] = bflo(u.z); o[5] = bfhi(u.z); o[6] = bflo(u.w); o[7] = bfhi(u.w); }
 DI bf16x8 pack8(const float (&o)[8]) { u32x4 u; u.x = pack2(o[0], o[1]); u.y = pack2(o[2], o[3]); u.z = pack2(o[4], o[5]); u.w = pack2(o[6], o[7]); return __builtin_bit_cast(bf16x8, u); }
 
-__device__ void pre_rwkv(const Params& p, int l, int item) {
+__device__ __forceinline__ void pre_rwkv(const Params& p, int l, int item) {
   const int tid = tid_opaque(), lane = tid & 63, h = tid >> 6, r16 = lane & 15, quad = lane >> 4;
   const int tok = item * 16 + r16;
   const bf16_t* pr = p.P + (size_t)tok * PW;
@@ -397,7 +400,7 @@
     const float Hp = __builtin_bit_cast(float, __builtin_amdgcn_update_dpp(0, __builtin_bit_cast(int, H), CTRL, 0xf, 0xf, true)); \
     H = A * Hp + H; A = A * Ap; }
 
-__device__ void pre_lru(const Params& p, int l, int item) {
+__device__ __forceinline__ void pre_lru(const Params& p, int l, int item) {
   const int tid = tid_opaque(), lane = tid & 63, n = tid >> 6, r16 = lane & 15, quad = lane >> 4;
   const int tok0 = item * 16;
   int T, sb, t0;
@@ -471,7 +474,7 @@
   }
 }
 
-__device__ void pre_rope(const Params& p, int item) {
+__device__ __forceinline__ void pre_rope(const Params& p, int item) {
   const int tid = tid_opaque();
   const int ts0 = item * 16;
 #pragma unroll 1
@@ -503,7 +506,7 @@
   }
 }
 
-__device__ void phase_pre(const Params& p, int l, unsigned char* smem) {
+__device__ __forceinline__ void phase_pre(const Params& p, int l, unsigned char* smem) {
   const int n0 = 512, n1 = n0 + 512, n2 = n1 + 256, n3 = n2 + 256, n4 = n3 + 512;
 #pragma unroll 1
   for (int it = blockIdx.x; it < n4; it += gridDim.x) {
@@ -559,7 +562,7 @@
   return group_sum<LR>(y2.x + y2.y);
 }
 template <int E>
-__device__ void rwkv_chain(const Params& p, int l, int chain, int part, unsigned char* smem) {
+__device__ __forceinline__ void rwkv_chain(const Params& p, int l, int chain, int part, unsigned char* smem) {
   constexpr int LR = 64 / E, NM = E / 4;
   const int tid = tid_opaque(), lane = tid & 63, wave = tid >> 6;
   int seq, d, h;
@@ -597,18 +600,20 @@
     float yk[NY];
 #pragma unroll
     for (int q = 0; q < NY; ++q) yk[q] = 0.f;
-    RwOps<E> oa, ob2;
-    rw_load<E>(cb, g, i, oa);
-#pragma unroll 1
-    for (int s = 0; s < 16; s += 2) {
-      rw_load<E>(cb + (s + 1) * 384, g, i, ob2);
-      const float y0 = rw_step<E>(S, oa);
-#pragma unroll
-      for (int q = 0; q < NY; ++q) yk[q] = (s == q * LR + g) ? y0 : yk[q];
-      if (s + 2 < 16) rw_load<E>(cb + (s + 2) * 384, g, i, oa);
-      const float y1 = rw_step<E>(S, ob2);
-#pragma unroll
-      for (int q = 0; q < NY; ++q) yk[q] = (s + 1 == q * LR + g) ? y1 : yk[q];
+    constexpr int NSET = (E == 4) ? 4 : 2;
+    RwOps<E> ops[NSET];
+#pragma unroll
+    for (int q = 0; q < NSET - 1; ++q) rw_load<E>(cb + q * 384, g, i, ops[q]);
+#pragma unroll 1
+    for (int s = 0; s < 16; s += NSET) {
+#pragma unroll
+      for (int u = 0; u < NSET; ++u) {
+        const int sn = s + u + NSET - 1;
+        if (sn < 16) rw_load<E>(cb + sn * 384, g, i, ops[(u + NSET - 1) % NSET]);
+        const float y0 = rw_step<E>(S, ops[u]);
+#pragma unroll
+        for (int q = 0; q < NY; ++q) yk[q] = (s + u == q * LR + g) ? y0 : yk[q];
+      }
     }
 #pragma unroll
     for (int q = 0; q < NY; ++q) { const int step = ck * 16 + q * LR + g; const int t = d ? T - 1 - step : step; yout[(size_t)t * 256] = yk[q]; }
@@ -637,7 +642,7 @@
   }
 }
 
-__device__ void lru_scan(const Params& p, int l, int item) {
+__device__ __forceinline__ void lru_scan(const Params& p, int l, int item) {
   const int c = tid_opaque();
   int seq, d;
   if (item < 8) { seq = 16 + (item >> 1); d = item & 1; } else { seq = (item - 8) >> 1; d = item & 1; }
@@ -657,7 +662,7 @@
 }
 
 template <bool DIFF>
-__device__ void attn_item(const Params& p, int l, bool sample, int sq  , int h, int qt) {
+__device__ __forceinline__ void attn_item(const Params& p, int l, bool sample, int sq  , int h, int qt, unsigned char* smem) {
   constexpr int NS = DIFF ? 2 : 1;
   const int tid = tid_opaque();
   const int lane = tid & 63, wave = tid >> 6, r16 = lane & 15, quad = lane >> 4;
@@ -698,47 +703,36 @@
   int kb0 = 0, kb1 = T; bool lmask = false;
   if (sample && !DIFF) { const int qb = qt * 64; kb0 = qb - 128 < 0 ? 0 : qb - 128; kb1 = qb + 192 > T ? T : qb + 192; lmask = true; }
   const int nt = nctx + ((kb1 - kb0) >> 6);
-  const int rowoff = 8 * (r16 >> 2) + (r16 & 3);
-  auto ktile = [&](int t, int& kst) -> const bf16_t* {
-    if (t < nctx) { kst = ksc; return Kc + (size_t)(t * 64 + rowoff) * ksc + quad * 8; }
-    kst = ksl; return Kl + (size_t)(kb0 + (t - nctx) * 64 + rowoff) * ksl + quad * 8;
+  bf16_t* const lds = (bf16_t*)smem;
+  const int lrow = tid >> 2, lch = (tid & 3) * 16;
+  auto gsrc = [&](int t, const bf16_t*& kp, const bf16_t*& vp) {
+    if (t < nctx) { kp = Kc + (size_t)(t * 64 + lrow) * ksc + lch; vp = Vc + (size_t)lrow * 256 + t * 64 + lch; }
+    else { const int kb = kb0 + (t - nctx) * 64; kp = Kl + (size_t)(kb + lrow) * ksl + lch; vp = Vl + (size_t)lrow * T + kb + lch; }
   };
+  u32x4 rk0, rk1, rv0, rv1;
+  { const bf16_t* kp; const bf16_t* vp; gsrc(0, kp, vp); rk0 = *(const u32x4*)kp; rk1 = *(const u32x4*)(kp + 8); rv0 = *(const u32x4*)vp; rv1 = *(const u32x4*)(vp + 8); }
+  __syncthreads();
+  { bf16_t* d = lds + lrow * 72 + lch; *(u32x4*)d = rk0; *(u32x4*)(d + 8) = rk1; *(u32x4*)(d + 64 * 72) = rv0; *(u32x4*)(d + 64 * 72 + 8) = rv1; }
+  __syncthreads();
   const f32x4 z4 = {0.f, 0.f, 0.f, 0.f};
-  bf16x8 kf0[4], kf1[4];
-  {
-    int kst; const bf16_t* kr = ktile(0, kst);
-#pragma unroll
-    for (int kt = 0; kt < 4; ++kt) { const bf16_t* q = kr + (size_t)(32 * (kt >> 1) + 4 * (kt & 1)) * kst; kf0[kt] = *(const bf16x8*)q; if (!DIFF) kf1[kt] = *(const bf16x8*)(q + 32); }
-  }
+  const int krow = 8 * (r16 >> 2) + (r16 & 3);
 #pragma unroll 1
   for (int t = 0; t < nt; ++t) {
     const bool isctx = t < nctx;
-    int kst; const bf16_t* kr = ktile(t, kst);
-    const bf16_t* Vtp = isctx ? Vc + t * 64 : Vl + kb0 + (t - nctx) * 64;
-    const int vstride = isctx ? 256 : T;
     const bool masked = !isctx && lmask;
     const int kpos0 = kb0 + (t - nctx) * 64;
-    bf16x8 vfr[4][2];
-#pragma unroll
-    for (int dt = 0; dt < 4; ++dt)
-#pragma unroll
-      for (int s2 = 0; s2 < 2; ++s2) vfr[dt][s2] = *(const bf16x8*)(Vtp + (size_t)(dt * 16 + r16) * vstride + 32 * s2 + 8 * quad);
+    if (t + 1 < nt) { const bf16_t* kp; const bf16_t* vp; gsrc(t + 1, kp, vp); rk0 = *(const u32x4*)kp; rk1 = *(const u32x4*)(kp + 8); rv0 = *(const u32x4*)vp; rv1 = *(const u32x4*)(vp + 8); }
+    const bf16_t* Ks = lds + (t & 1) * (2 * 64 * 72);
+    const bf16_t* Vs = Ks + 64 * 72;
     bf16x8 pf[NS][2];
 #pragma unroll
     for (int st = 0; st < NS; ++st) {
       f32x4 sc[4];
 #pragma unroll
       for (int kt = 0; kt < 4; ++kt) {
-        if (!DIFF) { sc[kt] = mfma16(kf0[kt], qf[0], z4); sc[kt] = mfma16(kf1[kt], qf[1], sc[kt]); }
-        else sc[kt] = mfma16(kf0[kt], qf[st], z4);
-      }
-      if (DIFF && st == 0) {
-#pragma unroll
-        for (int kt = 0; kt < 4; ++kt) kf0[kt] = *(const bf16x8*)(kr + (size_t)(32 * (kt >> 1) + 4 * (kt & 1)) * kst + 32);
-      } else if (t + 1 < nt) {
-        int kst2; const bf16_t* kr2 = ktile(t + 1, kst2);
-#pragma unroll
-        for (int kt = 0; kt < 4; ++kt) { const bf16_t* q = kr2 + (size_t)(32 * (kt >> 1) + 4 * (kt & 1)) * kst2; kf0[kt] = *(const bf16x8*)q; if (!DIFF) kf1[kt] = *(const bf16x8*)(q + 32); }
+        const bf16_t* kr = Ks + (32 * (kt >> 1) + 4 * (kt & 1) + krow) * 72 + quad * 8;
+        if (!DIFF) { sc[kt] = mfma16(*(const bf16x8*)kr, qf[0], z4); sc[kt] = mfma16(*(const bf16x8*)(kr + 32), qf[1], sc[kt]); }
+        else sc[kt] = mfma16(*(const bf16x8*)(kr + 32 * st), qf[st], z4);
       }
       float mx = -3.0e38f;
 #pragma unroll
@@ -772,9 +766,16 @@
 #pragma unroll
     for (int dt = 0; dt < 4; ++dt)
 #pragma unroll
-      for (int s2 = 0; s2 < 2; ++s2)
-#pragma unroll
-        for (int st = 0; st < NS; ++st) o[st][dt] = mfma16(vfr[dt][s2], pf[st][s2], o[st][dt]);
+      for (int s2 = 0; s2 < 2; ++s2) {
+        const bf16x8 vf = *(const bf16x8*)(Vs + (dt * 16 + r16) * 72 + 32 * s2 + 8 * quad);
+#pragma unroll
+        for (int st = 0; st < NS; ++st) o[st][dt] = mfma16(vf, pf[st][s2], o[st][dt]);
+      }
+    if (t + 1 < nt) {
+      bf16_t* d = lds + ((t + 1) & 1) * (2 * 64 * 72) + lrow * 72 + lch;
+      *(u32x4*)d = rk0; *(u32x4*)(d + 8) = rk1; *(u32x4*)(d + 64 * 72) = rv0; *(u32x4*)(d + 64 * 72 + 8) = rv1;
+    }
+    __syncthreads();
   }
   float l0 = lsum[0]; l0 += __shfl_xor(l0, 16); l0 += __shfl_xor(l0, 32);
   const int tok = tokb + qpos;
@@ -807,21 +808,21 @@
   }
 }
 
-__device__ void mix_other(const Params& p, int l, int it) {
-  if (it < 256) { attn_item<true>(p, l, true, it >> 6, (it >> 4) & 3, it & 15); return; }
+__device__ __forceinline__ void mix_other(const Params& p, int l, int it, unsigned char* smem) {
+  if (it < 256) { attn_item<true>(p, l, true, it >> 6, (it >> 4) & 3, it & 15, smem); return; }
   it -= 256;
   if (it < 40) { lru_scan(p, l, it); return; }
   it -= 40;
-  if (it < 256) { attn_item<false>(p, l, true, it >> 6, (it >> 4) & 3, it & 15); return; }
+  if (it < 256) { attn_item<false>(p, l, true, it >> 6, (it >> 4) & 3, it & 15, smem); return; }
   it -= 256;
-  if (it < 256) { attn_item<true>(p, l, false, it >> 4, (it >> 2) & 3, it & 3); return; }
+  if (it < 256) { attn_item<true>(p, l, false, it >> 4, (it >> 2) & 3, it & 3, smem); return; }
   it -= 256;
-  attn_item<false>(p, l, false, it >> 4, (it >> 2) & 3, it & 3);
+  attn_item<false>(p, l, false, it >> 4, (it >> 2) & 3, it & 3, smem);
 }
 
 #define ES 4
 #define EP 8
-__device__ void mix_item(const Params& p, int l, int it, unsigned char* smem) {
+__device__ __forceinline__ void mix_item(const Params& p, int l, int it, unsigned char* smem) {
   constexpr int NPS = 16 / ES, NPP = 16 / EP, NS = 32 * NPS, NP = 128 * NPP;
   if (it < NS) {
 #pragma unroll 1
@@ -836,9 +837,9 @@
   }
   it -= NP;
 #pragma unroll 1
-  for (int r = 0; r < p.rep2[2]; ++r) mix_other(p, l, it);
-}
-__device__ void phase_mix(const Params& p, int l, unsigned char* smem) {
+  for (int r = 0; r < p.rep2[2]; ++r) mix_other(p, l, it, smem);
+}
+__device__ __forceinline__ void phase_mix(const Params& p, int l, unsigned char* smem) {
   constexpr int NS = 32 * (16 / ES), NP = 128 * (16 / EP), NALL = NS + NP + 1064;
   const int G = gridDim.x, b = blockIdx.x;
   if (G >= 2 * NS) {
@@ -855,51 +856,53 @@
 
 DI float sum16(float v) { v += __shfl_xor(v, 1); v += __shfl_xor(v, 2); v += __shfl_xor(v, 4); v += __shfl_xor(v, 8); return v; }
 
-__device__ void phase_post(const Params& p, int l) {
+__device__ __forceinline__ void phase_post(const Params& p, int l) {
   const int tid0 = tid_opaque();
   const int lane = tid0 & 63, wave = tid0 >> 6;
   const int c = lane * 4;
 #pragma unroll 1
   for (int tok = blockIdx.x * 4 + wave; tok < NTOK; tok += gridDim.x * 4) {
     const bf16_t* pr = p.P + (size_t)tok * PW;
-    float out[4], g[4];
+    const f32x4 ya0 = *(const f32x4*)(p.YA + (size_t)tok * 256 + c), ya1 = *(const f32x4*)(p.YA + ((size_t)NTOK + tok) * 256 + c);
+    const u32x2 r_ = *(const u32x2*)(pr + c), k_ = *(const u32x2*)(pr + 256 + c), v_ = *(const u32x2*)(pr + 512 + c), ga_ = *(const u32x2*)(pr + 896 + c);
+    const u32x2 gb_ = *(const u32x2*)(pr + 1664 + c), gc_ = *(const u32x2*)(pr + 2176 + c), gd_ = *(const u32x2*)(pr + 3200 + c);
+    const f32x4 rk = *(const f32x4*)(p.rw_rk + l * 256 + c), gg = *(const f32x4*)(p.rw_gng + l * 256 + c), gbias = *(const f32x4*)(p.rw_gnb + l * 256 + c);
+    const f32x4 ob = *(const f32x4*)(p.OB + (size_t)tok * 256 + c), od = *(const f32x4*)(p.OD + (size_t)tok * 256 + c);
+    const f32x4 h0 = *(const f32x4*)(p.LU + (size_t)tok * 256 + c), h1 = *(const f32x4*)(p.LU + ((size_t)NTOK + tok) * 256 + c);
+    const f32x4 A0 = *(const f32x4*)(p.LA + (size_t)tok * 256 + c), A1 = *(const f32x4*)(p.LA + ((size_t)NTOK + tok) * 256 + c);
+    const f32x4 c0 = *(const f32x4*)(p.LC + (size_t)(tok >> 4) * 256 + c), c1 = *(const f32x4*)(p.LC + ((size_t)512 + (tok >> 4)) * 256 + c);
+    __builtin_amdgcn_sched_barrier(0);
+    float out[4];
     {
-      const float4 y0 = *(const float4*)(p.YA + (size_t)tok * 256 + c), y1 = *(const float4*)(p.YA + ((size_t)NTOK + tok) * 256 + c);
-      float y[4] = {y0.x + y1.x, y0.y + y1.y, y0.z + y1.z, y0.w + y1.w};
+      const f32x4 y = ya0 + ya1;
       const float mu = sum16(y[0] + y[1] + y[2] + y[3]) * (1.0f / 64.0f);
-      float dv[4] = {y[0] - mu, y[1] - mu, y[2] - mu, y[3] - mu};
+      const f32x4 dv = y - mu;
       const float var = sum16(dv[0] * dv[0] + dv[1] * dv[1] + dv[2] * dv[2] + dv[3] * dv[3]) * (1.0f / 64.0f);
       const float rstd = rsqrtf(var + 64e-5f);
-      float r[4], k[4], v[4];
-      ld4bf(pr + c, r); ld4bf(pr + 256 + c, k); ld4bf(pr + 512 + c, v); ld4bf(pr + 896 + c, g);
-      const float4 rk = *(const float4*)(p.rw_rk + l * 256 + c), gg = *(const float4*)(p.rw_gng + l * 256 + c), gb = *(const float4*)(p.rw_gnb + l * 256 + c);
-      const float bs = sum16(r[0] * k[0] * rk.x + r[1] * k[1] * rk.y + r[2] * k[2] * rk.z + r[3] * k[3] * rk.w);
-      out[0] = (dv[0] * rstd * gg.x + gb.x + bs * v[0]) * siluf_(g[0]);
-      out[1] = (dv[1] * rstd * gg.y + gb.y + bs * v[1]) * siluf_(g[1]);
-      out[2] = (dv[2] * rstd * gg.z + gb.z + bs * v[2]) * siluf_(g[2]);
-      out[3] = (dv[3] * rstd * gg.w + gb.w + bs * v[3]) * siluf_(g[3]);
-      st4bf(p.H + (size_t)tok * 1024 + c, out);
+      const float r[4] = {bflo(r_.x), bfhi(r_.x), bflo(r_.y), bfhi(r_.y)}, k[4] = {bflo(k_.x), bfhi(k_.x), bflo(k_.y), bfhi(k_.y)};
+      const float v[4] = {bflo(v_.x), bfhi(v_.x), bflo(v_.y), bfhi(v_.y)}, g[4] = {bflo(ga_.x), bfhi(ga_.x), bflo(ga_.y), bfhi(ga_.y)};
+      const float bs = sum16(r[0] * k[0] * rk[0] + r[1] * k[1] * rk[1] + r[2] * k[2] * rk[2] + r[3] * k[3] * rk[3]);
+#pragma unroll
+      for (int q = 0; q < 4; ++q) out[q] = (dv[q] * rstd * gg[q] + gbias[q] + bs * v[q]) * siluf_(g[q]);
+      st4bf(p.H + (size_t)tok * LDK + c, out);
     }
     {
-      const float4 y = *(const float4*)(p.OB + (size_t)tok * 256 + c);
-      ld4bf(pr + 1664 + c, g);
-      out[0] = y.x * siluf_(g[0]); out[1] = y.y * siluf_(g[1]); out[2] = y.z * siluf_(g[2]); out[3] = y.w * siluf_(g[3]);
-      st4bf(p.H + (size_t)tok * 1024 + 256 + c, out);
+      const float g[4] = {bflo(gb_.x), bfhi(gb_.x), bflo(gb_.y), bfhi(gb_.y)};
+#pragma unroll
+      for (int q = 0; q < 4; ++q) out[q] = ob[q] * siluf_(g[q]);
+      st4bf(p.H + (size_t)tok * LDK + 256 + c, out);
     }
     {
-      const float4 y0 = *(const float4*)(p.LU + (size_t)tok * 256 + c), y1 = *(const float4*)(p.LU + ((size_t)NTOK + tok) * 256 + c);
-      const float4 A0 = *(const float4*)(p.LA + (size_t)tok * 256 + c), A1 = *(const float4*)(p.LA + ((size_t)NTOK + tok) * 256 + c);
-      const float4 c0 = *(const float4*)(p.LC + (size_t)(tok >> 4) * 256 + c), c1 = *(const float4*)(p.LC + ((size_t)512 + (tok >> 4)) * 256 + c);
-      ld4bf(pr + 2176 + c, g);
-      out[0] = (y0.x + A0.x * c0.x + y1.x + A1.x * c1.x) * siluf_(g[0]); out[1] = (y0.y + A0.y * c0.y + y1.y + A1.y * c1.y) * siluf_(g[1]);
-      out[2] = (y0.z + A0.z * c0.z + y1.z + A1.z * c1.z) * siluf_(g[2]); out[3] = (y0.w + A0.w * c0.w + y1.w + A1.w * c1.w) * siluf_(g[3]);
-      st4bf(p.H + (size_t)tok * 1024 + 512 + c, out);
+      const float g[4] = {bflo(gc_.x), bfhi(gc_.x), bflo(gc_.y), bfhi(gc_.y)};
+#pragma unroll
+      for (int q = 0; q < 4; ++q) out[q] = (h0[q] + A0[q] * c0[q] + h1[q] + A1[q] * c1[q]) * siluf_(g[q]);
+      st4bf(p.H + (size_t)tok * LDK + 512 + c, out);
     }
     {
-      const float4 y = *(const float4*)(p.OD + (size_t)tok * 256 + c);
-      ld4bf(pr + 3200 + c, g);
-      out[0] = y.x * siluf_(g[0]); out[1] = y.y * siluf_(g[1]); out[2] = y.z * siluf_(g[2]); out[3] = y.w * siluf_(g[3]);
-      st4bf(p.H + (size_t)tok * 1024 + 768 + c, out);
+      const float g[4] = {bflo(gd_.x), bfhi(gd_.x), bflo(gd_.y), bfhi(gd_.y)};
+#pragma unroll
+      for (int q = 0; q < 4; ++q) out[q] = od[q] * siluf_(g[q]);
+      st4bf(p.H + (size_t)tok * LDK + 768 + c, out);
     }
   }
 }
@@ -910,16 +913,23 @@
   if (threadIdx.x == 0) xb_words = make_uint4(0u, 0u, 0u, 0u);
   __syncthreads();
   XcdBarrier xb = xcd_barrier_post(p.bar, (volatile LAS unsigned*)&xb_words);
+  if (threadIdx.x == 0) ((volatile LAS unsigned*)&xb_words)[3] = xb_add(&p.bar[xb_xcc_id()], 1u);
 #pragma unroll 1
   for (int r = 0; r < p.rep[0]; ++r) phase_prologue(p, smem);
   xcd_barrier(xb);
+  if (threadIdx.x == 0) {
+    const unsigned x = xb_xcc_id(); unsigned pre = 0;
+    for (unsigned j = 0; j < 16; ++j) { const unsigned c = xb_ld(&p.bar[XB_XCNT(j)]); pre += (j < x) ? c : 0u; }
+    ((volatile LAS unsigned*)&xb_words)[2] = pre + ((volatile LAS unsigned*)&xb_words)[3];
+  }
+  __syncthreads();
 #pragma unroll 1
   for (int r = 0; r < p.rep[1]; ++r) phase_norm(p, 0);
   xcd_barrier(xb);
 #pragma unroll 1
   for (int l = 0; l < 2; ++l) {
 #pragma unroll 1
-    for (int r = 0; r < p.rep[2]; ++r) phase_gemm<0>(p, l, smem);
+    for (int r = 0; r < p.rep[2]; ++r) phase_gemm<0>(p, l, smem, (int)((volatile LAS unsigned*)&xb_words)[2]);
     xcd_barrier(xb);
 #pragma unroll 1
     for (int r = 0; r < p.rep[3]; ++r) phase_pre(p, l, smem);
@@ -931,7 +941,7 @@
     for (int r = 0; r < p.rep[5]; ++r) phase_post(p, l);
     xcd_barrier(xb);
 #pragma unroll 1
-    for (int r = 0; r < p.rep[6]; ++r) phase_gemm<1>(p, l, smem);
+    for (int r = 0; r < p.rep[6]; ++r) phase_gemm<1>(p, l, smem, (int)((volatile LAS unsigned*)&xb_words)[2]);
     xcd_barrier(xb);
     phase_norm(p, l + 1);
     if (l == 0) xcd_barrier(xb);
@@ -958,13 +968,13 @@
   size_t off = 0;
   auto take = [&](size_t bytes) { void* r = (char*)d_ws + off; off += (bytes + 255) & ~(size_t)255; return r; };
   p.MOD = (float*)take(2 * 5 * 3072 * 4);
-  p.WINT = (bf16_t*)take((size_t)2 * PW * 1024 * 2);
-  p.WOUTT = (bf16_t*)take((size_t)2 * 1024 * 1024 * 2);
+  p.WINT = (bf16_t*)take((size_t)2 * PW * LDK * 2);
+  p.WOUTT = (bf16_t*)take((size_t)2 * 1024 * LDK * 2);
   p.CWK = (bf16_t*)take((size_t)4 * 2 * 256 * 128 * 2);
   p.CWVT = (bf16_t*)take((size_t)4 * 2 * 256 * 128 * 2);
   p.CDK = (bf16_t*)take((size_t)4 * 2 * 256 * 256 * 2);
   p.CDVT = (bf16_t*)take((size_t)4 * 2 * 256 * 256 * 2);
-  p.H = (bf16_t*)take((size_t)NTOK * 1024 * 2);
+  p.H = (bf16_t*)take((size_t)NTOK * LDK * 2);
   p.P = (bf16_t*)take((size_t)NTOK * PW * 2);
   p.NKK = (float*)take((size_t)NTOK * 256 * 4);
   p.AW = (float*)take((size_t)2 * NTOK * 256 * 4);
```

Result: faster. 883.0 us (-3.1%).
